# Optimization experiments

Measured on AMD Instinct MI355X. Metric: run time of the kernel, lower is better.

Reference implementation:

```python
"""Hybrid streaming-encoder residual block (DEPTH layers).

Each layer = [parallel-branch token-mixer sub-layer] + [SwiGLU channel-mixer sub-layer].
Both sub-layers use sandwich RMSNorm (pre and post) and adaLN shift/scale/gate
modulation computed from the per-sequence conditioning vector c.
Token-mixer branches (run on the same normalised, modulated input):
  A) Griffin recurrent branch: causal width-4 depthwise conv -> RG-LRU scan, times GeLU gate branch
  B) multi-scale causal pooling (windows 2/4/8/16 over 4 channel groups, PoolFormer pool-minus-identity)
Each branch is projected to D_MODEL, merged by per-channel sigmoid gates computed from the input,
then one output projection.
Inputs: x (BATCH, SEQ, D_MODEL), c (BATCH, D_MODEL), per-layer parameters with leading DEPTH axis.
Output: (BATCH, SEQ, D_MODEL).
"""
import jax, jax.numpy as jnp
from jax import lax

D_MODEL = 4096
BATCH = 2
SEQ = 8192
DEPTH = 1


RMS_EPS = 1e-6
LRU_WIDTH = D_MODEL
LRU_HEADS = 16
LRU_HEAD_DIM = LRU_WIDTH // LRU_HEADS
CONV_WIDTH = 4
LRU_C = 8.0
POOL_WINDOWS = (2, 4, 8, 16)
POOL_GROUPS = len(POOL_WINDOWS)
POOL_WIDTH = D_MODEL
POOL_GROUP_DIM = POOL_WIDTH // POOL_GROUPS
N_BRANCHES = 2
IN_WIDTH = 2 * LRU_WIDTH + POOL_WIDTH + N_BRANCHES * D_MODEL
D_FF = -(-8 * D_MODEL // (3 * 256)) * 256
N_MOD = 6


def _rmsnorm(x, g):
    x32 = x.astype(jnp.float32)
    y = x32 * lax.rsqrt(jnp.mean(x32 * x32, axis=-1, keepdims=True) + RMS_EPS)
    return y.astype(x.dtype) * g


def _modulate(u, shift, scale):
    return u * (1 + scale[:, None, :]) + shift[:, None, :]


def _causal_depthwise_conv(x, w, b):
    S = x.shape[1]
    xp = jnp.pad(x, ((0, 0), (CONV_WIDTH - 1, 0), (0, 0)))
    y = b
    for k in range(CONV_WIDTH):
        y = y + w[k] * xp[:, k:k + S]
    return y


def _block_diag_linear(x, w, b):
    B, S, _ = x.shape
    xh = x.reshape(B, S, LRU_HEADS, LRU_HEAD_DIM)
    return jnp.einsum('bshi,hij->bshj', xh, w).reshape(B, S, LRU_WIDTH) + b


def _rg_lru(x, w_a, b_a, w_x, b_x, lam):
    B, S, _ = x.shape
    r = jax.nn.sigmoid(_block_diag_linear(x, w_a, b_a).astype(jnp.float32))
    i = jax.nn.sigmoid(_block_diag_linear(x, w_x, b_x).astype(jnp.float32))
    log_a = -LRU_C * r * jax.nn.softplus(-lam.astype(jnp.float32))
    a = jnp.exp(log_a)
    u = jnp.sqrt(-jnp.expm1(2.0 * log_a)) * (i * x.astype(jnp.float32))

    def step(h, inp):
        a_t, u_t = inp
        h = a_t * h + u_t
        return h, h

    h0 = jnp.zeros((B, LRU_WIDTH), jnp.float32)
    _, hs = lax.scan(step, h0, (jnp.swapaxes(a, 0, 1), jnp.swapaxes(u, 0, 1)))
    return jnp.swapaxes(hs, 0, 1).astype(x.dtype)


def _multiscale_pool(p, pool_w, pool_scale):
    B, S, _ = p.shape
    p32 = p.astype(jnp.float32).reshape(B, S, POOL_GROUPS, POOL_GROUP_DIM)
    cs = jnp.cumsum(p32, axis=1)
    t = jnp.arange(S)
    outs = []
    for g, w in enumerate(POOL_WINDOWS):
        csg = cs[:, :, g]
        prev = jnp.pad(csg, ((0, 0), (w, 0), (0, 0)))[:, :S]
        cnt = jnp.minimum(t + 1, w).astype(jnp.float32)[None, :, None]
        outs.append((csg - prev) / cnt)
    pooled = (jnp.stack(outs, axis=2) - p32).astype(p.dtype)
    mixed = jnp.einsum('bsgi,gij->bsgj', pooled, pool_w).reshape(B, S, POOL_WIDTH)
    return mixed * pool_scale


def _normal(k, shape, fan_in):
    return jax.random.normal(k, shape, jnp.float32) * (fan_in ** -0.5)


def setup_inputs(seed: int = 0) -> dict:
    key = jax.random.key(seed)
    ks = jax.random.split(key, 24)
    L = DEPTH
    u = jax.random.uniform(ks[11], (L, LRU_WIDTH), jnp.float32, 0.9, 0.999)
    a0 = u ** (1.0 / LRU_C)
    lru_lambda = jnp.log(a0) - jnp.log1p(-a0)
    return {
        "x": jax.random.normal(ks[0], (BATCH, SEQ, D_MODEL), jnp.float32),
        "c": jax.random.normal(ks[1], (BATCH, D_MODEL), jnp.float32),
        "w_ada": _normal(ks[2], (L, D_MODEL, N_MOD * D_MODEL), D_MODEL),
        "b_ada": 0.02 * jax.random.normal(ks[3], (L, N_MOD * D_MODEL), jnp.float32),
        "g_mix_pre": 1.0 + 0.05 * jax.random.normal(ks[4], (L, D_MODEL), jnp.float32),
        "g_mix_post": 1.0 + 0.05 * jax.random.normal(ks[5], (L, D_MODEL), jnp.float32),
        "w_in": _normal(ks[6], (L, D_MODEL, IN_WIDTH), D_MODEL),
        "conv_w": _normal(ks[7], (L, CONV_WIDTH, LRU_WIDTH), CONV_WIDTH),
        "conv_b": 0.02 * jax.random.normal(ks[8], (L, LRU_WIDTH), jnp.float32),
        "w_rg_a": _normal(ks[9], (L, LRU_HEADS, LRU_HEAD_DIM, LRU_HEAD_DIM), LRU_HEAD_DIM),
        "b_rg_a": 0.02 * jax.random.normal(ks[10], (L, LRU_WIDTH), jnp.float32),
        "w_rg_x": _normal(ks[12], (L, LRU_HEADS, LRU_HEAD_DIM, LRU_HEAD_DIM), LRU_HEAD_DIM),
        "b_rg_x": 0.02 * jax.random.normal(ks[13], (L, LRU_WIDTH), jnp.float32),
        "lru_lambda": lru_lambda,
        "pool_w": _normal(ks[14], (L, POOL_GROUPS, POOL_GROUP_DIM, POOL_GROUP_DIM), POOL_GROUP_DIM),
        "pool_scale": 1.0 + 0.1 * jax.random.normal(ks[15], (L, POOL_WIDTH), jnp.float32),
        "w_branch_lru": _normal(ks[16], (L, LRU_WIDTH, D_MODEL), LRU_WIDTH),
        "w_branch_pool": _normal(ks[17], (L, POOL_WIDTH, D_MODEL), POOL_WIDTH),
        "w_o": _normal(ks[18], (L, D_MODEL, D_MODEL), D_MODEL),
        "g_ffn_pre": 1.0 + 0.05 * jax.random.normal(ks[19], (L, D_MODEL), jnp.float32),
        "g_ffn_post": 1.0 + 0.05 * jax.random.normal(ks[20], (L, D_MODEL), jnp.float32),
        "w_gate_up": _normal(ks[21], (L, D_MODEL, 2 * D_FF), D_MODEL),
        "w_down": _normal(ks[22], (L, D_FF, D_MODEL), D_FF),
    }


def reference(x, c, w_ada, b_ada, g_mix_pre, g_mix_post, w_in, conv_w, conv_b,
              w_rg_a, b_rg_a, w_rg_x, b_rg_x, lru_lambda, pool_w, pool_scale,
              w_branch_lru, w_branch_pool, w_o, g_ffn_pre, g_ffn_post, w_gate_up, w_down):
    splits = [LRU_WIDTH, 2 * LRU_WIDTH, 2 * LRU_WIDTH + POOL_WIDTH,
              2 * LRU_WIDTH + POOL_WIDTH + D_MODEL]
    c_act = jax.nn.silu(c)
    for l in range(DEPTH):
        mod = c_act @ w_ada[l] + b_ada[l]
        sh_m, sc_m, gt_m, sh_f, sc_f, gt_f = jnp.split(mod, N_MOD, axis=-1)

        u = _modulate(_rmsnorm(x, g_mix_pre[l]), sh_m, sc_m)
        proj = u @ w_in[l]
        xr, gr, xp, m_lru, m_pool = jnp.split(proj, splits, axis=-1)
        xr = _causal_depthwise_conv(xr, conv_w[l], conv_b[l])
        y_lru = _rg_lru(xr, w_rg_a[l], b_rg_a[l], w_rg_x[l], b_rg_x[l], lru_lambda[l]) * jax.nn.gelu(gr)
        y_pool = _multiscale_pool(xp, pool_w[l], pool_scale[l])
        merged = (jax.nn.sigmoid(m_lru) * (y_lru @ w_branch_lru[l])
                  + jax.nn.sigmoid(m_pool) * (y_pool @ w_branch_pool[l]))
        y = merged @ w_o[l]
        x = x + gt_m[:, None, :] * _rmsnorm(y, g_mix_post[l])

        u = _modulate(_rmsnorm(x, g_ffn_pre[l]), sh_f, sc_f)
        gate, up = jnp.split(u @ w_gate_up[l], 2, axis=-1)
        y = (jax.nn.silu(gate) * up) @ w_down[l]
        x = x + gt_f[:, None, :] * _rmsnorm(y, g_ffn_post[l])
    return x
```

## Files before the change

### kernel.hip

```cpp
#include <hip/hip_runtime.h>
#include <cstdio>
#include <cstdint>

#ifndef MK_N_LAUNCHES
#define MK_N_LAUNCHES 1
#endif

namespace pg8 {
#define PG8_LAS __attribute__((address_space(3)))
typedef unsigned short bf16_t;
typedef short bf16x8 __attribute__((ext_vector_type(8)));
typedef float f32x4 __attribute__((ext_vector_type(4)));
typedef unsigned u32x4 __attribute__((ext_vector_type(4)));
typedef unsigned u32x2 __attribute__((ext_vector_type(2)));
constexpr int BM = 256, BK = 64, HALF = 128, HTB = HALF * BK * 2  , STAGE_BYTES = 8 * HTB, NXCD = 8, WGM = 8;

__host__ __device__ __forceinline__ int lds_byte(int r, int c) { const int st = (r >> 4) * 2 + (c >> 5), rr = r & 15, cc = c & 31, ob = rr * 64 + cc * 2; return st * 1024 + (ob ^ (((ob >> 9) & 1) << 5)); }
__host__ __device__ __forceinline__ void stage_rc(int b, int& R, int& C) { const int st = b / 1024, sb = b % 1024, swz = sb ^ (((sb >> 9) & 1) << 5); R = (st >> 1) * 16 + swz / 64; C = (st & 1) * 32 + (swz % 64) / 2; }
__host__ __device__ __forceinline__ int perm32(int rho) { const int n = rho >> 4, i = rho & 15; return 8 * (i >> 2) + 4 * n + (i & 3); }

struct Unit { int pm, pn; };
struct Gemm { const bf16_t* A; const bf16_t* Bt; int M, N, K, lda, ldb, agshift; };

struct StaticOrder {
    int nM, nN, nwg, G, c;
    __host__ __device__ void init(int M, int N, int G_, int c_) { nM = M / BM; nN = N / BM; nwg = nM * nN; G = G_; c = c_; }
    __host__ __device__ bool next(int i, Unit& u) const {
        const long L = (long)i * G + c; if (L >= nwg) return false;
        int wgid = (int)L; { const int q = nwg / NXCD, r = nwg % NXCD, xcd = wgid % NXCD, off = wgid / NXCD; wgid = (xcd < r ? xcd * (q + 1) : r * (q + 1) + (xcd - r) * q) + off; }
        const int nig = WGM * nN, gid = wgid / nig, fm = gid * WGM, gsz = (nM - fm) < WGM ? (nM - fm) : WGM;
        u.pm = fm + ((wgid % nig) % gsz); u.pn = (wgid % nig) / gsz; return true;
    }
    __device__ __forceinline__ void a_ready(const Unit&) const {}
    __device__ __forceinline__ void done(const Unit&) const {}
};

struct FixedOrder : StaticOrder {
    __host__ __device__ bool next(int i, Unit& u) const { const bool ok = StaticOrder::next(i, u); u.pm = 0; u.pn = 0; return ok; }
};
__device__ __forceinline__ unsigned cvt_pk_bf16(float lo, float hi) { unsigned r; asm volatile("v_cvt_pk_bf16_f32 %0, %1, %2" : "=v"(r) : "v"(lo), "v"(hi)); return r; }
__device__ __forceinline__ float bf_lo(unsigned w) { return __uint_as_float(w << 16); }
__device__ __forceinline__ float bf_hi(unsigned w) { return __uint_as_float(w & 0xffff0000u); }
__device__ __forceinline__ float fast_rcp(float x) { return __builtin_amdgcn_rcpf(x); }
__device__ __forceinline__ float fast_exp(float x) { return __builtin_amdgcn_exp2f(x * 1.44269504088896f); }
__device__ __forceinline__ float sigmoidf_(float x) { return fast_rcp(1.0f + fast_exp(-x)); }
__device__ __forceinline__ float siluf_(float x) { return x * sigmoidf_(x); }
__device__ __forceinline__ float gelu_tanh_(float x) { const float z = 1.5957691216057308f * (x + 0.044715f * x * x * x); return x * sigmoidf_(z); }

struct EpiPlain {
    static constexpr bool PERM = true;
    bf16_t* O; int ldc;
    __device__ __forceinline__ void operator()(const f32x4 (&acc)[2][2][4][2], const Unit& u, int wr, int wc, int fr, int fq) const {
        const int row0 = u.pm * BM + wr * 64 + fr, col0 = u.pn * BM + wc * 32 + 8 * fq;
#pragma unroll
        for (int ai = 0; ai < 2; ++ai)
#pragma unroll
            for (int m = 0; m < 4; ++m) { bf16_t* rowp = O + (size_t)(row0 + ai * HALF + m * 16) * ldc + col0;
#pragma unroll
                for (int bj = 0; bj < 2; ++bj) { const f32x4 v0 = acc[ai][bj][m][0], v1 = acc[ai][bj][m][1];
                    u32x4 w; w.x = cvt_pk_bf16(v0[0], v0[1]); w.y = cvt_pk_bf16(v0[2], v0[3]); w.z = cvt_pk_bf16(v1[0], v1[1]); w.w = cvt_pk_bf16(v1[2], v1[3]);
                    *(u32x4*)(rowp + bj * HALF) = w; } }
    }
};
struct EpiScale {
    static constexpr bool PERM = true;
    bf16_t* O; int ldc; const float* scale;
    __device__ __forceinline__ void operator()(const f32x4 (&acc)[2][2][4][2], const Unit& u, int wr, int wc, int fr, int fq) const {
        const int row0 = u.pm * BM + wr * 64 + fr, col0 = u.pn * BM + wc * 32 + 8 * fq;
        f32x4 sv[2][2];
#pragma unroll
        for (int bj = 0; bj < 2; ++bj)
#pragma unroll
            for (int n = 0; n < 2; ++n) sv[bj][n] = *(const f32x4*)(scale + col0 + bj * HALF + 4 * n);
#pragma unroll
        for (int ai = 0; ai < 2; ++ai)
#pragma unroll
            for (int m = 0; m < 4; ++m) { bf16_t* rowp = O + (size_t)(row0 + ai * HALF + m * 16) * ldc + col0;
#pragma unroll
                for (int bj = 0; bj < 2; ++bj) { const f32x4 v0 = acc[ai][bj][m][0] * sv[bj][0], v1 = acc[ai][bj][m][1] * sv[bj][1];
                    u32x4 w; w.x = cvt_pk_bf16(v0[0], v0[1]); w.y = cvt_pk_bf16(v0[2], v0[3]); w.z = cvt_pk_bf16(v1[0], v1[1]); w.w = cvt_pk_bf16(v1[2], v1[3]);
                    *(u32x4*)(rowp + bj * HALF) = w; } }
    }
};
template <bool ADD> struct EpiGate {
    static constexpr bool PERM = true;
    bf16_t* O; int ldc; const bf16_t* Gt; int ldg;
    __device__ __forceinline__ void operator()(const f32x4 (&acc)[2][2][4][2], const Unit& u, int wr, int wc, int fr, int fq) const {
        const int row0 = u.pm * BM + wr * 64 + fr, col0 = u.pn * BM + wc * 32 + 8 * fq;
#pragma unroll
        for (int ai = 0; ai < 2; ++ai)
#pragma unroll
            for (int m = 0; m < 4; ++m) { const size_t row = (size_t)(row0 + ai * HALF + m * 16); bf16_t* rowp = O + row * ldc + col0; const bf16_t* gp = Gt + row * ldg + col0;
#pragma unroll
                for (int bj = 0; bj < 2; ++bj) { const u32x4 g = *(const u32x4*)(gp + bj * HALF); const f32x4 v0 = acc[ai][bj][m][0], v1 = acc[ai][bj][m][1];
                    float o[8];
                    o[0] = sigmoidf_(bf_lo(g.x)) * v0[0]; o[1] = sigmoidf_(bf_hi(g.x)) * v0[1]; o[2] = sigmoidf_(bf_lo(g.y)) * v0[2]; o[3] = sigmoidf_(bf_hi(g.y)) * v0[3];
                    o[4] = sigmoidf_(bf_lo(g.z)) * v1[0]; o[5] = sigmoidf_(bf_hi(g.z)) * v1[1]; o[6] = sigmoidf_(bf_lo(g.w)) * v1[2]; o[7] = sigmoidf_(bf_hi(g.w)) * v1[3];
                    if (ADD) { const u32x4 p = *(const u32x4*)(rowp + bj * HALF);
                        o[0] += bf_lo(p.x); o[1] += bf_hi(p.x); o[2] += bf_lo(p.y); o[3] += bf_hi(p.y); o[4] += bf_lo(p.z); o[5] += bf_hi(p.z); o[6] += bf_lo(p.w); o[7] += bf_hi(p.w); }
                    u32x4 w; w.x = cvt_pk_bf16(o[0], o[1]); w.y = cvt_pk_bf16(o[2], o[3]); w.z = cvt_pk_bf16(o[4], o[5]); w.w = cvt_pk_bf16(o[6], o[7]);
                    *(u32x4*)(rowp + bj * HALF) = w; }
                asm volatile("" ::: "memory"); }
    }
};
struct EpiSwiglu {
    static constexpr bool PERM = true;
    bf16_t* O; int ldc;
    __device__ __forceinline__ void operator()(const f32x4 (&acc)[2][2][4][2], const Unit& u, int wr, int wc, int fr, int fq) const {
        const int row0 = u.pm * BM + wr * 64 + fr, col0 = u.pn * HALF + wc * 32 + 8 * fq;
#pragma unroll
        for (int ai = 0; ai < 2; ++ai)
#pragma unroll
            for (int m = 0; m < 4; ++m) { bf16_t* rowp = O + (size_t)(row0 + ai * HALF + m * 16) * ldc + col0;
                const f32x4 g0 = acc[ai][0][m][0], g1 = acc[ai][0][m][1], u0 = acc[ai][1][m][0], u1 = acc[ai][1][m][1];
                u32x4 w; w.x = cvt_pk_bf16(siluf_(g0[0]) * u0[0], siluf_(g0[1]) * u0[1]); w.y = cvt_pk_bf16(siluf_(g0[2]) * u0[2], siluf_(g0[3]) * u0[3]);
                w.z = cvt_pk_bf16(siluf_(g1[0]) * u1[0], siluf_(g1[1]) * u1[1]); w.w = cvt_pk_bf16(siluf_(g1[2]) * u1[2], siluf_(g1[3]) * u1[3]);
                *(u32x4*)rowp = w; }
    }
};
struct EpiRg {
    static constexpr bool PERM = false;
    const bf16_t* XC; unsigned* AU; const float* b_a; const float* b_x; const float* sp8; int ldx;
    __device__ __forceinline__ void operator()(const f32x4 (&acc)[2][2][4][2], const Unit& u, int wr, int wc, int fr, int fq) const {
        const int row0 = u.pm * BM + wr * 64 + fr, chb = u.pn * HALF + wc * 32 + 4 * fq;
#pragma unroll
        for (int n = 0; n < 2; ++n) { const int ch = chb + 16 * n;
            const f32x4 ba = *(const f32x4*)(b_a + ch), bx = *(const f32x4*)(b_x + ch), sp = *(const f32x4*)(sp8 + ch);
#pragma unroll
            for (int ai = 0; ai < 2; ++ai)
#pragma unroll
                for (int m = 0; m < 4; ++m) { const size_t row = (size_t)(row0 + ai * HALF + m * 16);
                    const u32x2 xw = *(const u32x2*)(XC + row * ldx + ch);
                    const float xv[4] = {bf_lo(xw.x), bf_hi(xw.x), bf_lo(xw.y), bf_hi(xw.y)};
                    const f32x4 rp = acc[ai][0][m][n] + ba, ip = acc[ai][1][m][n] + bx;
                    unsigned w[4];
#pragma unroll
                    for (int j = 0; j < 4; ++j) { const float r = sigmoidf_(rp[j]), ig = sigmoidf_(ip[j]); const float la = sp[j] * r, x2 = la + la;
                        const float poly = x2 * (1.0f + x2 * (0.5f + x2 * (0.16666667f + x2 * (0.041666668f + x2 * (0.0083333338f + x2 * 0.0013888889f)))));
                        const float em1 = (x2 > -0.25f) ? poly : (fast_exp(x2) - 1.0f);
                        const float mult = __builtin_sqrtf(fmaxf(-em1, 0.0f));
                        w[j] = cvt_pk_bf16(la, mult * ig * xv[j]); }
                    u32x4 o; o.x = w[0]; o.y = w[1]; o.z = w[2]; o.w = w[3];
                    *(u32x4*)(AU + row * ldx + ch) = o;
                    asm volatile("" ::: "memory"); __builtin_amdgcn_sched_barrier(0); } }
    }
};

template <class Epi, class Sched, bool ALIGN_EPI = false, bool SP2 = false>
__device__ __forceinline__ void gemm_phase(PG8_LAS unsigned char* lds, const Gemm g, const Sched& S, const Epi& E) {
    const int tid = threadIdx.x, wid = __builtin_amdgcn_readfirstlane(tid >> 6), lane = tid & 63, wr = wid >> 2, wc = wid & 3, fr = lane & 15, fq = lane >> 4;
    const int K = g.K, nt = K / BK;
    unsigned voffA[2], voffB[2];
#pragma unroll
    for (int i = 0; i < 2; ++i) { int R, C; stage_rc(tid * 16 + i * 8192, R, C); const int Rb = Epi::PERM ? ((R & ~31) + perm32(R & 31)) : R;
        voffA[i] = (unsigned)(R * g.lda + C) * 2u; voffB[i] = (unsigned)(Rb * g.ldb + C) * 2u; }
    const size_t kstep = (size_t)(BK * 2);
    const size_t hstepA = (size_t)HALF * g.lda * 2, hstepB = (size_t)HALF * g.ldb * 2;
    const size_t tstepA = 2 * hstepA, tstepB = 2 * hstepB;
    const unsigned ldsw = (unsigned)wid * 1024u;
    const int aoff = lds_byte(wr * 64 + fr, fq * 8), boff = lds_byte(wc * 32 + fr, fq * 8);
#define PG8_SA(b, h) (((b) * 2 + (h)) * HTB)
#define PG8_SB(b, h) ((4 + (b) * 2 + (h)) * HTB)
#define PG8_STAGE(bufoff, gbase, voff) do { _Pragma("unroll") for (int _i = 0; _i < 2; ++_i) \
        __builtin_amdgcn_global_load_lds((const unsigned*)((const char*)(gbase) + (voff)[_i]), (PG8_LAS unsigned*)(lds + (bufoff) + ldsw + _i * 8192), 16, 0, 0); } while (0)
#define PG8_LDA(dst, b, h) do { _Pragma("unroll") for (int m = 0; m < 4; ++m) _Pragma("unroll") for (int k = 0; k < 2; ++k) dst[m][k] = *(const PG8_LAS bf16x8*)(lds + PG8_SA(b, h) + aoff + m * 2048 + k * 1024); } while (0)
#define PG8_LDB(dst, b, h) do { _Pragma("unroll") for (int n = 0; n < 2; ++n) _Pragma("unroll") for (int k = 0; k < 2; ++k) dst[n][k] = *(const PG8_LAS bf16x8*)(lds + PG8_SB(b, h) + boff + n * 2048 + k * 1024); } while (0)
#define PG8_MMA(ai, bj, At, Bt) do { __builtin_amdgcn_s_setprio(1); _Pragma("unroll") for (int m = 0; m < 4; ++m) _Pragma("unroll") for (int n = 0; n < 2; ++n) _Pragma("unroll") for (int k = 0; k < 2; ++k) \
        acc[ai][bj][m][n] = __builtin_amdgcn_mfma_f32_16x16x32_bf16(Bt[n][k], At[m][k], acc[ai][bj][m][n], 0, 0, 0); __builtin_amdgcn_s_setprio(0); } while (0)
#define PG8_WAIT_V(n) asm volatile("s_waitcnt vmcnt(" #n ")" ::: "memory")
#define PG8_WAIT_L(n) asm volatile("s_waitcnt lgkmcnt(" #n ")" ::: "memory")
#define PG8_BAR __builtin_amdgcn_s_barrier()
#define PG8_SCHED __builtin_amdgcn_sched_barrier(0)
#define PG8_ABASE(u) ((const char*)g.A + (size_t)(u).pm * tstepA + (size_t)((u).pn >> g.agshift) * (size_t)K * 2)
#define PG8_BBASE(u) ((const char*)g.Bt + (size_t)(u).pn * tstepB)
    Unit cur, nxt; int ui = 0;
    if (!S.next(0, cur)) return;
    f32x4 acc[2][2][4][2];
#pragma unroll
    for (int a = 0; a < 2; ++a)
#pragma unroll
        for (int b = 0; b < 2; ++b)
#pragma unroll
            for (int m = 0; m < 4; ++m)
#pragma unroll
                for (int n = 0; n < 2; ++n) acc[a][b][m][n] = (f32x4){0.f, 0.f, 0.f, 0.f};
    bf16x8 At[4][2], B0[2][2], B1[2][2];
    const char* cA = PG8_ABASE(cur); const char* cB = PG8_BBASE(cur);
    S.a_ready(cur);
    if constexpr (SP2) {
        PG8_STAGE(PG8_SB(0, 0), cB, voffB); PG8_STAGE(PG8_SB(0, 1), cB + hstepB, voffB); PG8_STAGE(PG8_SA(0, 0), cA, voffA); PG8_STAGE(PG8_SA(0, 1), cA + hstepA, voffA);
        if (wr == 1) PG8_BAR;
        PG8_WAIT_V(2); PG8_BAR;
        PG8_STAGE(PG8_SB(1, 0), cB + kstep, voffB); PG8_STAGE(PG8_SA(1, 0), cA + kstep, voffA); PG8_STAGE(PG8_SB(1, 1), cB + hstepB + kstep, voffB);
        PG8_WAIT_V(6); PG8_BAR;
    } else {
        PG8_STAGE(PG8_SB(0, 0), cB, voffB); PG8_STAGE(PG8_SA(0, 0), cA, voffA); PG8_STAGE(PG8_SB(0, 1), cB + hstepB, voffB); PG8_STAGE(PG8_SA(0, 1), cA + hstepA, voffA);
        if (wr == 1) PG8_BAR;
        PG8_WAIT_V(4); PG8_BAR;
        PG8_STAGE(PG8_SB(1, 0), cB + kstep, voffB); PG8_STAGE(PG8_SA(1, 0), cA + kstep, voffA); PG8_STAGE(PG8_SB(1, 1), cB + hstepB + kstep, voffB);
        PG8_WAIT_V(6); PG8_BAR;
    }
    for (;;) {
        const bool has_next = S.next(ui + 1, nxt);
        const char* nA = has_next ? PG8_ABASE(nxt) : cA; const char* nB = has_next ? PG8_BBASE(nxt) : cB;
#pragma unroll 1
        for (int t = 0; t < nt; t += 2) {
            const bool last = (t == nt - 2);
            const char* a1 = cA + (size_t)(t + 1) * kstep;
            const char* a2 = last ? nA : cA + (size_t)(t + 2) * kstep; const char* b2 = last ? nB : cB + (size_t)(t + 2) * kstep;
            const char* a3 = a2 + kstep; const char* b3 = b2 + kstep;
            if (last && has_next) S.a_ready(nxt);
            if constexpr (SP2) {
            PG8_LDB(B0, 0, 0); PG8_LDB(B1, 0, 1); PG8_SCHED; PG8_LDA(At, 0, 0); PG8_STAGE(PG8_SA(1, 1), a1 + hstepA, voffA);
            PG8_WAIT_V(8); PG8_WAIT_L(0); PG8_BAR; PG8_MMA(0, 0, At, B0); PG8_MMA(0, 1, At, B1); PG8_BAR; PG8_SCHED;
            PG8_LDA(At, 0, 1); PG8_STAGE(PG8_SB(0, 0), b2, voffB); PG8_STAGE(PG8_SB(0, 1), b2 + hstepB, voffB); PG8_STAGE(PG8_SA(0, 0), a2, voffA);
            PG8_WAIT_V(8); PG8_WAIT_L(0); PG8_BAR; PG8_MMA(1, 0, At, B0); PG8_MMA(1, 1, At, B1); PG8_BAR; PG8_SCHED;
            PG8_LDB(B0, 1, 0); PG8_LDB(B1, 1, 1); PG8_SCHED; PG8_LDA(At, 1, 0); PG8_STAGE(PG8_SA(0, 1), a2 + hstepA, voffA);
            PG8_WAIT_V(8); PG8_WAIT_L(0); PG8_BAR; PG8_MMA(0, 0, At, B0); PG8_MMA(0, 1, At, B1); PG8_BAR; PG8_SCHED;
            PG8_LDA(At, 1, 1); PG8_STAGE(PG8_SB(1, 0), b3, voffB); PG8_STAGE(PG8_SB(1, 1), b3 + hstepB, voffB); PG8_STAGE(PG8_SA(1, 0), a3, voffA);
            PG8_WAIT_V(8); PG8_WAIT_L(0); PG8_BAR; PG8_MMA(1, 0, At, B0); PG8_MMA(1, 1, At, B1); PG8_BAR; PG8_SCHED;
            } else {
            PG8_LDB(B0, 0, 0); PG8_SCHED; PG8_LDA(At, 0, 0); PG8_STAGE(PG8_SA(1, 1), a1 + hstepA, voffA);
            PG8_WAIT_L(8); PG8_BAR; PG8_WAIT_L(0); PG8_MMA(0, 0, At, B0); PG8_BAR; PG8_SCHED;
            PG8_LDB(B1, 0, 1); PG8_STAGE(PG8_SB(0, 0), b2, voffB);
            PG8_BAR; PG8_WAIT_L(0); PG8_MMA(0, 1, At, B1); PG8_BAR;
            PG8_LDA(At, 0, 1); PG8_STAGE(PG8_SA(0, 0), a2, voffA);
            PG8_BAR; PG8_WAIT_L(0); PG8_MMA(1, 0, At, B0); PG8_BAR; PG8_SCHED;
            PG8_STAGE(PG8_SB(0, 1), b2 + hstepB, voffB);
            PG8_WAIT_V(6); PG8_BAR; PG8_MMA(1, 1, At, B1); PG8_BAR;
            PG8_LDB(B0, 1, 0); PG8_SCHED; PG8_LDA(At, 1, 0); PG8_STAGE(PG8_SA(0, 1), a2 + hstepA, voffA);
            PG8_WAIT_L(8); PG8_BAR; PG8_WAIT_L(0); PG8_MMA(0, 0, At, B0); PG8_BAR; PG8_SCHED;
            PG8_LDB(B1, 1, 1); PG8_STAGE(PG8_SB(1, 0), b3, voffB);
            PG8_BAR; PG8_WAIT_L(0); PG8_MMA(0, 1, At, B1); PG8_BAR;
            PG8_LDA(At, 1, 1); PG8_STAGE(PG8_SA(1, 0), a3, voffA);
            PG8_BAR; PG8_WAIT_L(0); PG8_MMA(1, 0, At, B0); PG8_BAR; PG8_SCHED;
            PG8_STAGE(PG8_SB(1, 1), b3 + hstepB, voffB);
            PG8_WAIT_V(6); PG8_BAR; PG8_MMA(1, 1, At, B1); PG8_BAR;
            }
        }
        if constexpr (ALIGN_EPI) { if (wr == 0) PG8_BAR; }
        E(acc, cur, wr, wc, fr, fq); S.done(cur);
        if (!has_next) break;
#pragma unroll
        for (int a = 0; a < 2; ++a)
#pragma unroll
            for (int b = 0; b < 2; ++b)
#pragma unroll
                for (int m = 0; m < 4; ++m)
#pragma unroll
                    for (int n = 0; n < 2; ++n) acc[a][b][m][n] = (f32x4){0.f, 0.f, 0.f, 0.f};
        cur = nxt; cA = nA; cB = nB; ++ui;
        if constexpr (ALIGN_EPI) { if (wr == 1) PG8_BAR; }
    }
    PG8_WAIT_V(0);
    if constexpr (!ALIGN_EPI) { if (wr == 0) PG8_BAR; }
    PG8_BAR;
#undef PG8_SA
#undef PG8_SB
#undef PG8_STAGE
#undef PG8_LDA
#undef PG8_LDB
#undef PG8_MMA
#undef PG8_WAIT_V
#undef PG8_WAIT_L
#undef PG8_BAR
#undef PG8_SCHED
#undef PG8_ABASE
#undef PG8_BBASE
}
}

constexpr int NWAVES = 8;
constexpr int N_LAUNCHES = MK_N_LAUNCHES;
constexpr int NPH = 13;
constexpr int BATCH = 2, SEQ = 8192, D = 4096, M = BATCH * SEQ;
constexpr int NIN = 5 * D;
constexpr int DFF = 11008, NGU = 2 * DFF;
constexpr int NMOD = 6 * D;
constexpr int HEADS = 16, HD = 256, PGRP = 4, PGD = 1024;
constexpr float RMS_EPS = 1e-6f;
constexpr int SCAN_T = 128, SCAN_NC = SEQ / SCAN_T;

constexpr size_t MiB = 1u << 20;
constexpr size_t WS_CTL = 0, CTL_ZERO_BYTES = 1 * MiB;
constexpr size_t WS_MOD = 1 * MiB;
constexpr size_t WS_SP8 = WS_MOD + 256 * 1024;
constexpr size_t WS_CP = WS_MOD + 512 * 1024;
constexpr size_t WS_WRG = 2 * MiB;
constexpr size_t WS_WPOOL = 6 * MiB;
constexpr size_t WS_WBL = 14 * MiB;
constexpr size_t WS_WBP = 46 * MiB;
constexpr size_t WS_WO = 78 * MiB;
constexpr size_t WS_WIN = 110 * MiB;
constexpr size_t WS_XC = 110 * MiB;
constexpr size_t WS_MERGED = 110 * MiB;
constexpr size_t WS_SCANC = 240 * MiB;
constexpr size_t WS_U = 270 * MiB;
constexpr size_t WS_POOLED = 270 * MiB;
constexpr size_t WS_PROJ = 398 * MiB;
constexpr size_t WS_WGU = 398 * MiB;
constexpr size_t WS_WDN = 570 * MiB;
constexpr size_t WS_H = 656 * MiB;
constexpr size_t WS_AU = 1038 * MiB;
constexpr size_t WS_Y = 1038 * MiB;
constexpr size_t WS_Y2 = 1166 * MiB;
constexpr size_t WS_YL = 1294 * MiB;
constexpr size_t WS_X1B = 1294 * MiB;
constexpr size_t WS_YP = 1422 * MiB;
constexpr size_t WS_END = 1550 * MiB;
static_assert(WS_WIN + (size_t)NIN * D * 2 <= WS_U && WS_SCANC + 4 * MiB <= WS_U && WS_XC + (size_t)M * D * 2 <= WS_SCANC, "ws map 1");
static_assert(WS_U + (size_t)M * D * 2 <= WS_PROJ && WS_PROJ + (size_t)M * NIN * 2 <= WS_AU, "ws map 2");
static_assert(WS_WGU + (size_t)NGU * D * 2 <= WS_WDN && WS_WDN + (size_t)D * DFF * 2 <= WS_H && WS_H + (size_t)M * DFF * 2 <= WS_AU, "ws map 3");
static_assert(WS_AU + (size_t)M * D * 4 <= WS_YL && WS_Y2 + (size_t)M * D * 2 <= WS_YL && WS_YP + (size_t)M * D * 2 <= WS_END, "ws map 4");
constexpr int CW_TMO = 0;
constexpr int CW_BAR = 4096;

constexpr int RING_OFF = 0, RING_BYTES = 131072;
constexpr int LDSCTL_OFF = RING_BYTES, MISC_OFF = LDSCTL_OFF + 320;
constexpr int LDS_BYTES = 147456;
static_assert(MISC_OFF + 128 <= LDS_BYTES, "LDS map");

#define GAS __attribute__((address_space(1)))
#define LAS __attribute__((address_space(3)))
typedef unsigned short bf16;
typedef unsigned v4u __attribute__((ext_vector_type(4)));
typedef unsigned v2u __attribute__((ext_vector_type(2)));
typedef float f32x4 __attribute__((ext_vector_type(4)));
typedef float f32x2 __attribute__((ext_vector_type(2)));
typedef GAS unsigned gu32;
#define RLX_AGENT __ATOMIC_RELAXED, __HIP_MEMORY_SCOPE_AGENT
#define LDS_WAIT() asm volatile("s_waitcnt lgkmcnt(0)" ::: "memory")
#define VM_WAIT() asm volatile("s_waitcnt vmcnt(0)" ::: "memory")
using pg8::cvt_pk_bf16; using pg8::bf_lo; using pg8::bf_hi;

#define XB_TMO      128
#define XB_XCNT(j)  (256  + 64 * (j))
#define XB_XSUB(j)  (1280 + 64 * (j))
#define XB_XGEN(j)  (2304 + 64 * (j))
#define XB_TOP      3328
#define XB_TOPGEN   3392
#define XCD_BAR_WORDS 3456
#define XB_SPIN_CAP (1u << 18)

__device__ __forceinline__ unsigned xb_ld(unsigned* p)              { return __hip_atomic_load(p, __ATOMIC_RELAXED, __HIP_MEMORY_SCOPE_AGENT); }
__device__ __forceinline__ unsigned xb_add(unsigned* p, unsigned v) { return __hip_atomic_fetch_add(p, v, __ATOMIC_RELAXED, __HIP_MEMORY_SCOPE_AGENT); }
__device__ __forceinline__ unsigned xb_xcc_id() { return (unsigned)__builtin_amdgcn_s_getreg((3 << 11) | 20) & 0xFu; }
#define XB_SPIN(cond, bar) do { unsigned _sp = 0; while (cond) { __builtin_amdgcn_s_sleep(1); \
    if ((++_sp & 255u) == 0u) { if (xb_ld(&(bar)[XB_TMO])) break; if (_sp > XB_SPIN_CAP) { atomicAdd(&(bar)[XB_TMO], 1u); break; } } } } while (0)

struct XcdBarrier {
    unsigned* bar; unsigned x;
    volatile LAS unsigned* st;
};
__device__ __forceinline__ XcdBarrier xcd_barrier_post(unsigned* bar, volatile LAS unsigned* st) {
    XcdBarrier b; b.bar = bar; b.x = xb_xcc_id(); b.st = st;
    if (threadIdx.x == 0) (void)xb_add(&bar[XB_XCNT(b.x)], 1u);
    return b;
}
__device__ __forceinline__ void xcd_barrier_complete(unsigned* bar, unsigned x, unsigned& nloc, unsigned& nx) {
    const unsigned G = gridDim.x * gridDim.y * gridDim.z;
    unsigned sum, cnt, mine, sp = 0u;
    for (;;) {
        sum = 0u; cnt = 0u; mine = 0u;
#pragma unroll
        for (unsigned j = 0; j < 16; ++j) { const unsigned c = xb_ld(&bar[XB_XCNT(j)]); sum += c; cnt += (c > 0u) ? 1u : 0u; mine = (j == x) ? c : mine; }
        if (sum == G) break;
        __builtin_amdgcn_s_sleep(1);
        if ((++sp & 255u) == 0u) { if (xb_ld(&bar[XB_TMO])) break; if (sp > XB_SPIN_CAP) { atomicAdd(&bar[XB_TMO], 1u); break; } }
    }
    nloc = mine > 0u ? mine : 1u; nx = cnt > 0u ? cnt : 1u;
}
__device__ __forceinline__ void xcd_barrier(const XcdBarrier& b) {
    asm volatile("s_waitcnt vmcnt(0)" ::: "memory");
    __syncthreads();
    if (threadIdx.x == 0) {
        unsigned* bar = b.bar;
        __builtin_amdgcn_s_waitcnt(0);
        unsigned nloc = b.st[0], nx = b.st[1];
        if (nloc == 0u) { xcd_barrier_complete(bar, b.x, nloc, nx); b.st[0] = nloc; b.st[1] = nx; }
        const unsigned old = xb_add(&bar[XB_XSUB(b.x)], 1u);
        const unsigned gen = old / nloc;
        if (old + 1u == (gen + 1u) * nloc) {
            __builtin_amdgcn_fence(__ATOMIC_RELEASE, "agent");
            asm volatile("s_waitcnt vmcnt(0)" ::: "memory");
            const unsigned og = xb_add(&bar[XB_TOP], 1u);
            const unsigned tg = og / nx;
            if (og + 1u == (tg + 1u) * nx) xb_add(&bar[XB_TOPGEN], 1u);
            else XB_SPIN(xb_ld(&bar[XB_TOPGEN]) == tg, bar);
            __builtin_amdgcn_fence(__ATOMIC_ACQUIRE, "agent");
            xb_add(&bar[XB_XGEN(b.x)], 1u);
            asm volatile("s_waitcnt vmcnt(0)" ::: "memory");
        } else {
            XB_SPIN(xb_ld(&bar[XB_XGEN(b.x)]) == gen, bar);
            __builtin_amdgcn_fence(__ATOMIC_ACQUIRE, "agent");
            asm volatile("s_waitcnt vmcnt(0)" ::: "memory");
        }
    }
    __syncthreads();
}

__device__ __forceinline__ float wave_sum(float v) {
#pragma unroll
    for (int o = 1; o < 64; o <<= 1) v += __shfl_xor(v, o);
    return v;
}
__device__ __forceinline__ float dot4(f32x4 a) { return (a.x * a.x + a.y * a.y) + (a.z * a.z + a.w * a.w); }

#ifndef FAKEQ
#define FAKEQ 0
#endif
__device__ __forceinline__ float fq8(float v, float inv, float sc) { float q = __builtin_rintf(v * inv); q = fminf(fmaxf(q, -127.f), 127.f); return q * sc; }
__device__ __forceinline__ void transpose_item(const float* W, int N, bf16* WT, int ldk, int k0, int n0, int drow0, LAS float* scr, int lane, const unsigned* cmax = nullptr) {
#pragma unroll 8
    for (int i = 0; i < 32; ++i) { const int kk = 2 * i + (lane >> 5); scr[kk * 33 + (lane & 31)] = W[(size_t)(k0 + kk) * N + n0 + (lane & 31)]; }
    LDS_WAIT(); asm volatile("" ::: "memory");
    const int c = lane & 7;
#pragma unroll
    for (int j = 0; j < 4; ++j) { const int n = (lane >> 3) + 8 * j; const LAS float* s = scr + (8 * c) * 33 + n;
        v4u o;
        if (cmax) { const float am = fmaxf(__uint_as_float(cmax[n0 + n]), 1e-30f), sc = am * (1.0f / 127.0f), inv = 127.0f / am;
            o.x = cvt_pk_bf16(fq8(s[0 * 33], inv, sc), fq8(s[1 * 33], inv, sc)); o.y = cvt_pk_bf16(fq8(s[2 * 33], inv, sc), fq8(s[3 * 33], inv, sc));
            o.z = cvt_pk_bf16(fq8(s[4 * 33], inv, sc), fq8(s[5 * 33], inv, sc)); o.w = cvt_pk_bf16(fq8(s[6 * 33], inv, sc), fq8(s[7 * 33], inv, sc)); }
        else { o.x = cvt_pk_bf16(s[0 * 33], s[1 * 33]); o.y = cvt_pk_bf16(s[2 * 33], s[3 * 33]); o.z = cvt_pk_bf16(s[4 * 33], s[5 * 33]); o.w = cvt_pk_bf16(s[6 * 33], s[7 * 33]); }
        *(v4u*)(WT + (size_t)(drow0 + n) * ldk + k0 + 8 * c) = o; }
    LDS_WAIT(); asm volatile("" ::: "memory");
}
template <int DMAP>
__device__ __forceinline__ void transpose_matrix(const float* W, int K, int N, bf16* WT, int ldk, int drow_off, LAS float* scr, int lane, int gw, int NGW, int& itbase, const unsigned* cmax = nullptr) {
    const int nblk = N / 32, nitems = (K / 64) * nblk;
    int it = gw - (itbase % NGW); if (it < 0) it += NGW;
    for (; it < nitems; it += NGW) {
        const int kb = it / nblk, nb = it % nblk, n0 = 32 * nb;
        int drow;
        if (DMAP == 1) { const int isup = n0 >= DFF ? 1 : 0, j = n0 - isup * DFF; drow = (j >> 7) * 256 + isup * 128 + (j & 127); }
        else drow = n0;
        transpose_item(W, N, WT, ldk, 64 * kb, n0, drow_off + drow, scr, lane, cmax);
    }
    itbase += nitems;
}

__device__ __forceinline__ void col_amax(const float* W, int K, int N, unsigned* cmax, int gtid, int gthreads) {
    const int ng = N / 4, nks = K / 256;
    for (int it = gtid; it < ng * nks; it += gthreads) { const int cgp = it % ng, ks = it / ng;
        const float* p = W + (size_t)ks * 256 * N + cgp * 4; f32x4 m = {0.f, 0.f, 0.f, 0.f};
#pragma unroll 8
        for (int k = 0; k < 256; ++k) { const f32x4 w = *(const f32x4*)(p + (size_t)k * N); m.x = fmaxf(m.x, fabsf(w.x)); m.y = fmaxf(m.y, fabsf(w.y)); m.z = fmaxf(m.z, fabsf(w.z)); m.w = fmaxf(m.w, fabsf(w.w)); }
        atomicMax(cmax + cgp * 4 + 0, __float_as_uint(m.x)); atomicMax(cmax + cgp * 4 + 1, __float_as_uint(m.y)); atomicMax(cmax + cgp * 4 + 2, __float_as_uint(m.z)); atomicMax(cmax + cgp * 4 + 3, __float_as_uint(m.w)); }
}
__device__ __forceinline__ void unpack4(const v2u q, float (&f)[4]) { f[0] = bf_lo(q.x); f[1] = bf_hi(q.x); f[2] = bf_lo(q.y); f[3] = bf_hi(q.y); }
template <int W>
__device__ __forceinline__ void conv_pool_chunk(const bf16* PROJ, bf16* XC, bf16* POOLED, const float* conv_w, const float* conv_b, int chunk, int ch0) {
    float cw[4][4], cb[4];
#pragma unroll
    for (int k = 0; k < 4; ++k) { const f32x4 a = *(const f32x4*)(conv_w + k * D + ch0); cw[k][0] = a.x; cw[k][1] = a.y; cw[k][2] = a.z; cw[k][3] = a.w; }
    { const f32x4 a = *(const f32x4*)(conv_b + ch0); cb[0] = a.x; cb[1] = a.y; cb[2] = a.z; cb[3] = a.w; }
    const size_t row0 = (size_t)chunk * 64; const int t0 = (int)(row0 % SEQ);
    const bf16* pr = PROJ + row0 * NIN + ch0;
    float cx[4][4];
    v2u ph[W];
    float s[4];
#pragma unroll
    for (int j = 0; j < 4; ++j) s[j] = 0.f;
#pragma unroll
    for (int q = 0; q < 4; ++q)
#pragma unroll
        for (int j = 0; j < 4; ++j) cx[q][j] = 0.f;
#pragma unroll
    for (int q = 0; q < W; ++q) ph[q] = (v2u){0u, 0u};
    if (t0 > 0) {
#pragma unroll
        for (int q = 1; q <= 3; ++q) { const v2u x = *(const v2u*)(pr - (ptrdiff_t)q * NIN); unpack4(x, cx[(64 - q) & 3]); }
#pragma unroll
        for (int q = 1; q < W; ++q) { const v2u x = *(const v2u*)(pr + 2 * D - (ptrdiff_t)q * NIN); ph[(64 - q) & (W - 1)] = x; float f[4]; unpack4(x, f);
#pragma unroll
            for (int j = 0; j < 4; ++j) s[j] += f[j]; }
    }
    const bf16* p = pr; bf16* xo = XC + row0 * D + ch0; bf16* po = POOLED + row0 * D + ch0;
#pragma unroll 1
    for (int rb = 0; rb < 4; ++rb) {
#pragma unroll
        for (int rr = 0; rr < 16; ++rr) { const int r = rb * 16 + rr;
            const v2u xn = *(const v2u*)p; const v2u pn = *(const v2u*)(p + 2 * D);
            float xf[4]; unpack4(xn, xf);
            float a[4];
#pragma unroll
            for (int j = 0; j < 4; ++j) a[j] = cb[j] + cw[0][j] * cx[(rr + 1) & 3][j] + cw[1][j] * cx[(rr + 2) & 3][j] + cw[2][j] * cx[(rr + 3) & 3][j] + cw[3][j] * xf[j];
#pragma unroll
            for (int j = 0; j < 4; ++j) cx[rr & 3][j] = xf[j];
            { v2u o; o.x = cvt_pk_bf16(a[0], a[1]); o.y = cvt_pk_bf16(a[2], a[3]); *(v2u*)xo = o; }
            float pf[4], of[4]; unpack4(pn, pf); unpack4(ph[rr & (W - 1)], of);
            ph[rr & (W - 1)] = pn;
            const int t = t0 + r; const int cnt = (t + 1 < W) ? (t + 1) : W; const float inv = 1.0f / (float)cnt;
#pragma unroll
            for (int j = 0; j < 4; ++j) { s[j] += pf[j] - of[j]; a[j] = s[j] * inv - pf[j]; }
            { v2u o; o.x = cvt_pk_bf16(a[0], a[1]); o.y = cvt_pk_bf16(a[2], a[3]); *(v2u*)po = o; }
            p += NIN; xo += D; po += D;
            if ((rr & 7) == 7) asm volatile("" ::: "memory");
        }
    }
}

struct Args { const float* in[23]; float* out; unsigned char* ws; int ph_lo, ph_hi, li, pad; };

__global__ void __launch_bounds__(NWAVES * 64, 2) fwd_kernel(Args args) {
    extern __shared__ __attribute__((aligned(16))) unsigned char lds_raw[];
    LAS unsigned char* lds = (LAS unsigned char*)lds_raw;
    volatile LAS unsigned* MISC = (volatile LAS unsigned*)(lds + MISC_OFF);
    const int tid = threadIdx.x, lane = tid & 63, wave = __builtin_amdgcn_readfirstlane(tid >> 6);
    const int G = gridDim.x; const int bx = blockIdx.x; const int vcu = (G % 8 == 0) ? (bx % 8) * (G / 8) + bx / 8 : bx;
    unsigned char* ws = args.ws;
    gu32* ctl = (gu32*)(ws + WS_CTL);
    const float* x = args.in[0]; const float* cvec = args.in[1]; const float* w_ada = args.in[2]; const float* b_ada = args.in[3];
    const float* g_mix_pre = args.in[4]; const float* g_mix_post = args.in[5]; const float* w_in = args.in[6]; const float* conv_w = args.in[7]; const float* conv_b = args.in[8];
    const float* w_rg_a = args.in[9]; const float* b_rg_a = args.in[10]; const float* w_rg_x = args.in[11]; const float* b_rg_x = args.in[12]; const float* lam = args.in[13];
    const float* pool_w = args.in[14]; const float* pool_scale = args.in[15]; const float* w_bl = args.in[16]; const float* w_bp = args.in[17]; const float* w_o = args.in[18];
    const float* g_ffn_pre = args.in[19]; const float* g_ffn_post = args.in[20]; const float* w_gu = args.in[21]; const float* w_dn = args.in[22];
    float* out = args.out;
    float* mod = (float*)(ws + WS_MOD); float* sp8 = (float*)(ws + WS_SP8);
    bf16* Wrg_t = (bf16*)(ws + WS_WRG); bf16* Wpool_t = (bf16*)(ws + WS_WPOOL); bf16* Wbl_t = (bf16*)(ws + WS_WBL); bf16* Wbp_t = (bf16*)(ws + WS_WBP); bf16* Wo_t = (bf16*)(ws + WS_WO);
    bf16* Win_t = (bf16*)(ws + WS_WIN); bf16* Wgu_t = (bf16*)(ws + WS_WGU); bf16* Wdn_t = (bf16*)(ws + WS_WDN);
    bf16* U = (bf16*)(ws + WS_U); bf16* PROJ = (bf16*)(ws + WS_PROJ); bf16* XC = (bf16*)(ws + WS_XC); bf16* POOLED = (bf16*)(ws + WS_POOLED);
    unsigned* AU = (unsigned*)(ws + WS_AU); float* SCP = (float*)(ws + WS_SCANC); float* SCH = SCP + BATCH * SCAN_NC * D;
    bf16* YL = (bf16*)(ws + WS_YL); bf16* YP = (bf16*)(ws + WS_YP); bf16* MERGED = (bf16*)(ws + WS_MERGED); bf16* Y = (bf16*)(ws + WS_Y); bf16* Y2 = (bf16*)(ws + WS_Y2); bf16* H = (bf16*)(ws + WS_H); bf16* X1B = (bf16*)(ws + WS_X1B);

    for (int u = tid; u < (LDS_BYTES - LDSCTL_OFF) / 4; u += NWAVES * 64) ((LAS unsigned*)(lds + LDSCTL_OFF))[u] = 0u;
    __syncthreads();
    XcdBarrier bar; bar.bar = (unsigned*)(ctl + CW_BAR) + args.li * XCD_BAR_WORDS; bar.x = 0; bar.st = nullptr;
    if (N_LAUNCHES != NPH) bar = xcd_barrier_post((unsigned*)(ctl + CW_BAR) + args.li * XCD_BAR_WORDS, MISC + 8);
#define GRID_BAR() do { if (N_LAUNCHES != NPH) xcd_barrier(bar); } while (0)
    const int lo = args.ph_lo, hi = args.ph_hi;
#ifndef PH_MASK
#define PH_MASK 0x1fff
#endif
#define IN(k) (((PH_MASK >> (k)) & 1) && lo <= (k) && (k) < hi)
#ifndef DUP_MASK
#define DUP_MASK 0

#endif
#define DUP(k) ((DUP_MASK >> (k)) & 1)
#define REP(k) _Pragma("unroll 1") for (int rep_ = 0; rep_ < DUP(k) + 1; ++rep_)
#define BOTH(k) (IN(k) && IN((k) + 1))
    const int gw = vcu * NWAVES + wave, NGW = G * NWAVES;
    unsigned* cmax_in = (unsigned*)(ws + 512 * 1024); unsigned* cmax_gu = (unsigned*)(ws + 640 * 1024);

    if (IN(0)) REP(0) {
#if FAKEQ
        col_amax(w_in, D, NIN, cmax_in, bx * NWAVES * 64 + tid, G * NWAVES * 64); col_amax(w_gu, D, NGU, cmax_gu, bx * NWAVES * 64 + tid, G * NWAVES * 64);
#endif
        {
            LAS float* cact = (LAS float*)lds; LAS float* red = (LAS float*)(lds + 32768);
            for (int i = tid; i < BATCH * D; i += NWAVES * 64) { const float v = cvec[i]; cact[i] = pg8::siluf_(v); }
            __syncthreads();
            const int cg = tid % 24, kg = tid / 24;
            for (int g = vcu; g < NMOD / 96; g += G) {
                if (kg < 21) {
                    f32x4 a0 = {0.f, 0.f, 0.f, 0.f}, a1 = {0.f, 0.f, 0.f, 0.f};
                    const float* wp = w_ada + (size_t)g * 96 + cg * 4;
#pragma unroll 8
                    for (int k = kg; k < D; k += 21) { const f32x4 w = *(const f32x4*)(wp + (size_t)k * NMOD); const float c0 = cact[k], c1 = cact[D + k]; a0 += w * c0; a1 += w * c1; }
                    LAS float* rp = red + (kg * 24 + cg) * 8;
                    rp[0] = a0.x; rp[1] = a0.y; rp[2] = a0.z; rp[3] = a0.w; rp[4] = a1.x; rp[5] = a1.y; rp[6] = a1.z; rp[7] = a1.w;
                }
                __syncthreads();
                if (tid < 192) { const int cgo = tid >> 3, r = tid & 7, b = r >> 2, j = r & 3; float s = 0.f;
#pragma unroll
                    for (int q = 0; q < 21; ++q) s += red[(q * 24 + cgo) * 8 + r];
                    const int n = g * 96 + cgo * 4 + j; mod[b * NMOD + n] = s + b_ada[n]; }
                __syncthreads();
            }
        }
        for (int i = bx * NWAVES * 64 + tid; i < D; i += G * NWAVES * 64) { const float l = lam[i]; sp8[i] = -8.0f * log1pf(expf(-l)); }
        {
            LAS float* scr = (LAS float*)(lds + wave * 16384);
            int itbase = 0;
#if !FAKEQ
            transpose_matrix<0>(w_in, D, NIN, Win_t, D, 0, scr, lane, gw, NGW, itbase);
#endif
            for (int h = 0; h < HEADS; ++h) {
                const int nblk = HD / 32, nitems = (HD / 64) * nblk * 2;
                int it = gw - (itbase % NGW); if (it < 0) it += NGW;
                for (; it < nitems; it += NGW) { const int which = it / ((HD / 64) * nblk), r = it % ((HD / 64) * nblk), kb = r / nblk, nb = r % nblk, n0 = 32 * nb;
                    const float* W = (which ? w_rg_x : w_rg_a) + (size_t)h * HD * HD;
                    transpose_item(W, HD, Wrg_t, HD, 64 * kb, n0, h * 512 + (n0 >> 7) * 256 + which * 128 + (n0 & 127), scr, lane); }
                itbase += nitems;
            }
            for (int gi = 0; gi < PGRP; ++gi) transpose_matrix<0>(pool_w + (size_t)gi * PGD * PGD, PGD, PGD, Wpool_t, PGD, gi * PGD, scr, lane, gw, NGW, itbase);
            transpose_matrix<0>(w_bl, D, D, Wbl_t, D, 0, scr, lane, gw, NGW, itbase);
            transpose_matrix<0>(w_bp, D, D, Wbp_t, D, 0, scr, lane, gw, NGW, itbase);
            transpose_matrix<0>(w_o, D, D, Wo_t, D, 0, scr, lane, gw, NGW, itbase);
        }
        if (BOTH(0)) GRID_BAR();
    }

    if (IN(1)) REP(1) {
#if FAKEQ
        { LAS float* scr = (LAS float*)(lds + wave * 16384); int itbase = 0; transpose_matrix<0>(w_in, D, NIN, Win_t, D, 0, scr, lane, gw, NGW, itbase, cmax_in); }
        __syncthreads();
#endif
        LAS float* cA = (LAS float*)lds; LAS float* cB = cA + D;
        int cur_b = -1;
        for (int chunk = vcu; chunk < M / 64; chunk += G) {
            const int b = chunk / (SEQ / 64);
            if (b != cur_b) { __syncthreads();
                for (int i = tid; i < D; i += NWAVES * 64) { cA[i] = g_mix_pre[i] * (1.0f + mod[b * NMOD + 1 * D + i]); cB[i] = mod[b * NMOD + 0 * D + i]; }
                __syncthreads(); cur_b = b; }
            for (int r = wave; r < 64; r += NWAVES) { const size_t row = (size_t)chunk * 64 + r;
                const f32x4* xr = (const f32x4*)(x + row * D) + lane;
                f32x4 v[16]; float s = 0.f;
#pragma unroll
                for (int j = 0; j < 16; ++j) { v[j] = xr[64 * j]; s += dot4(v[j]); }
                const float rstd = 1.0f / sqrtf(wave_sum(s) * (1.0f / D) + RMS_EPS);
                v2u* o8 = (v2u*)(U + row * D) + lane;
#if FAKEQ
                float am = 0.f;
#pragma unroll
                for (int j = 0; j < 16; ++j) { const f32x4 a = ((const LAS f32x4*)cA)[lane + 64 * j], bb = ((const LAS f32x4*)cB)[lane + 64 * j]; v[j] = v[j] * rstd * a + bb;
                    am = fmaxf(fmaxf(am, fmaxf(fabsf(v[j].x), fabsf(v[j].y))), fmaxf(fabsf(v[j].z), fabsf(v[j].w))); }
#pragma unroll
                for (int o = 1; o < 64; o <<= 1) am = fmaxf(am, __shfl_xor(am, o));
                am = fmaxf(am, 1e-30f); const float qs = am * (1.0f / 127.0f), qi = 127.0f / am;
#pragma unroll
                for (int j = 0; j < 16; ++j) { v2u w; w.x = cvt_pk_bf16(fq8(v[j].x, qi, qs), fq8(v[j].y, qi, qs)); w.y = cvt_pk_bf16(fq8(v[j].z, qi, qs), fq8(v[j].w, qi, qs)); o8[64 * j] = w; }
#else
#pragma unroll
                for (int j = 0; j < 16; ++j) { const f32x4 a = ((const LAS f32x4*)cA)[lane + 64 * j], bb = ((const LAS f32x4*)cB)[lane + 64 * j]; const f32x4 o = v[j] * rstd * a + bb;
                    v2u w; w.x = cvt_pk_bf16(o.x, o.y); w.y = cvt_pk_bf16(o.z, o.w); o8[64 * j] = w; }
#endif
            }
        }
        if (BOTH(1)) GRID_BAR();
    }

    if (IN(2)) {
#define P2_BODY do { pg8::Gemm g{U, Win_t, M, NIN, D, D, D, 30}; pg8::StaticOrder S; S.init(M, NIN, G, bx); \
        pg8::EpiPlain E{PROJ, NIN}; \
        pg8::gemm_phase<pg8::EpiPlain, pg8::StaticOrder, true, true>(lds + RING_OFF, g, S, E); } while (0)
        P2_BODY; if (DUP(2)) { P2_BODY; }
#ifdef PROBE_FIXED
        { pg8::Gemm g{U, Win_t, M, NIN, D, D, D, 30}; pg8::FixedOrder S; S.init(M, NIN, G, bx);
          pg8::EpiPlain E{(bf16*)(ws + WS_AU), NIN};
          pg8::gemm_phase<pg8::EpiPlain, pg8::FixedOrder, true, true>(lds + RING_OFF, g, S, E); }
#endif
        if (BOTH(2)) GRID_BAR();
    }

    if (IN(3)) REP(3) {
        for (int id = gw; id < (M / 64) * 16; id += NGW) { const int chunk = id >> 4, cgp = id & 15, ch0 = cgp * 256 + lane * 4;
            switch (cgp >> 2) {
                case 0: conv_pool_chunk<2>(PROJ, XC, POOLED, conv_w, conv_b, chunk, ch0); break;
                case 1: conv_pool_chunk<4>(PROJ, XC, POOLED, conv_w, conv_b, chunk, ch0); break;
                case 2: conv_pool_chunk<8>(PROJ, XC, POOLED, conv_w, conv_b, chunk, ch0); break;
                default: conv_pool_chunk<16>(PROJ, XC, POOLED, conv_w, conv_b, chunk, ch0); break;
            }
        }
        if (BOTH(3)) GRID_BAR();
    }

    if (IN(4)) {
#define P4_BODY do { \
        { pg8::Gemm g{XC, Wrg_t, M, HEADS * 512, HD, D, HD, 1}; pg8::StaticOrder S; S.init(M, HEADS * 512, G, bx); \
          pg8::EpiRg E{XC, AU, b_rg_a, b_rg_x, sp8, D}; \
          pg8::gemm_phase<pg8::EpiRg, pg8::StaticOrder, true, true>(lds + RING_OFF, g, S, E); } \
        { pg8::Gemm g{POOLED, Wpool_t, M, D, PGD, D, PGD, 2}; pg8::StaticOrder S; S.init(M, D, G, bx); \
          pg8::EpiScale E{YP, D, pool_scale}; \
          pg8::gemm_phase<pg8::EpiScale, pg8::StaticOrder, true, true>(lds + RING_OFF, g, S, E); } } while (0)
        P4_BODY; if (DUP(4)) { P4_BODY; }
        if (BOTH(4)) GRID_BAR();
    }

    if (IN(5)) REP(5) {
        for (int id = gw; id < BATCH * SCAN_NC * 16; id += NGW) { const int cgp = id & 15, chunk = (id >> 4) % SCAN_NC, b = id / (16 * SCAN_NC);
            const int ch = cgp * 256 + lane * 4; const size_t row0 = (size_t)b * SEQ + (size_t)chunk * SCAN_T;
            const v4u* p = (const v4u*)(AU + row0 * D + ch);
            float S[4] = {0.f, 0.f, 0.f, 0.f}, h[4] = {0.f, 0.f, 0.f, 0.f};
#pragma unroll 8
            for (int r = 0; r < SCAN_T; ++r) { const v4u w = p[(size_t)r * (D / 4)]; const unsigned ww[4] = {w.x, w.y, w.z, w.w};
#pragma unroll
                for (int j = 0; j < 4; ++j) { const float l = bf_lo(ww[j]), u = bf_hi(ww[j]); h[j] = pg8::fast_exp(l) * h[j] + u; S[j] += l; } }
            const size_t o = ((size_t)(b * SCAN_NC + chunk)) * D + ch;
            *(f32x4*)(SCP + o) = (f32x4){pg8::fast_exp(S[0]), pg8::fast_exp(S[1]), pg8::fast_exp(S[2]), pg8::fast_exp(S[3])}; *(f32x4*)(SCH + o) = (f32x4){h[0], h[1], h[2], h[3]};
        }
        if (BOTH(5)) GRID_BAR();
    }

    if (IN(6)) REP(6) {
        for (int id = gw; id < BATCH * SCAN_NC * 16; id += NGW) { const int cgp = id & 15, chunk = (id >> 4) % SCAN_NC, b = id / (16 * SCAN_NC);
            const int ch = cgp * 256 + lane * 4; const size_t row0 = (size_t)b * SEQ + (size_t)chunk * SCAN_T;
            f32x4 hc = {0.f, 0.f, 0.f, 0.f};
#pragma unroll 8
            for (int c = 0; c < chunk; ++c) { const size_t o = ((size_t)(b * SCAN_NC + c)) * D + ch; const f32x4 P = *(const f32x4*)(SCP + o), Hh = *(const f32x4*)(SCH + o); hc = P * hc + Hh; }
            float h[4] = {hc.x, hc.y, hc.z, hc.w};
            const v4u* p = (const v4u*)(AU + row0 * D + ch); const v2u* gp = (const v2u*)(PROJ + row0 * NIN + D + ch); v2u* yo = (v2u*)(YL + row0 * D + ch);
#pragma unroll 8
            for (int r = 0; r < SCAN_T; ++r) { const v4u w = p[(size_t)r * (D / 4)]; const v2u gq = gp[(size_t)r * (NIN / 4)]; const unsigned ww[4] = {w.x, w.y, w.z, w.w};
                const float gg[4] = {bf_lo(gq.x), bf_hi(gq.x), bf_lo(gq.y), bf_hi(gq.y)}; float y[4];
#pragma unroll
                for (int j = 0; j < 4; ++j) { const float l = bf_lo(ww[j]), u = bf_hi(ww[j]); h[j] = pg8::fast_exp(l) * h[j] + u; y[j] = h[j] * pg8::gelu_tanh_(gg[j]); }
                v2u o; o.x = cvt_pk_bf16(y[0], y[1]); o.y = cvt_pk_bf16(y[2], y[3]); yo[(size_t)r * (D / 4)] = o; }
        }
        if (BOTH(6)) GRID_BAR();
    }

    if (IN(7)) {
#define P7_BODY do { \
        { pg8::Gemm g{YL, Wbl_t, M, D, D, D, D, 30}; pg8::StaticOrder S; S.init(M, D, G, bx); \
          pg8::EpiGate<false> E{MERGED, D, PROJ + 3 * D, NIN}; \
          pg8::gemm_phase<pg8::EpiGate<false>, pg8::StaticOrder, true, true>(lds + RING_OFF, g, S, E); } \
        { pg8::Gemm g{YP, Wbp_t, M, D, D, D, D, 30}; pg8::StaticOrder S; S.init(M, D, G, bx); \
          pg8::EpiGate<true> E{MERGED, D, PROJ + 4 * D, NIN}; \
          pg8::gemm_phase<pg8::EpiGate<true>, pg8::StaticOrder, true, true>(lds + RING_OFF, g, S, E); } } while (0)
        P7_BODY; if (DUP(7)) { P7_BODY; }
        if (BOTH(7)) GRID_BAR();
    }

    if (IN(8)) {
#define P8_BODY do { pg8::Gemm g{MERGED, Wo_t, M, D, D, D, D, 30}; pg8::StaticOrder S; S.init(M, D, G, bx); \
        pg8::EpiPlain E{Y, D}; \
        pg8::gemm_phase<pg8::EpiPlain, pg8::StaticOrder, true, true>(lds + RING_OFF, g, S, E); } while (0)
        P8_BODY; if (DUP(8)) { P8_BODY; }
        if (BOTH(8)) GRID_BAR();
    }

    if (IN(9)) REP(9) {
        {
            LAS float* cG = (LAS float*)lds; LAS float* cA = cG + D; LAS float* cB = cA + D;
            int cur_b = -1;
            for (int chunk = vcu; chunk < M / 64; chunk += G) {
                const int b = chunk / (SEQ / 64);
                if (b != cur_b) { __syncthreads();
                    for (int i = tid; i < D; i += NWAVES * 64) { cG[i] = mod[b * NMOD + 2 * D + i] * g_mix_post[i]; cA[i] = g_ffn_pre[i] * (1.0f + mod[b * NMOD + 4 * D + i]); cB[i] = mod[b * NMOD + 3 * D + i]; }
                    __syncthreads(); cur_b = b; }
                for (int r = wave; r < 64; r += NWAVES) { const size_t row = (size_t)chunk * 64 + r;
                    const f32x4* xr = (const f32x4*)(x + row * D) + lane; const v2u* yr = (const v2u*)(Y + row * D) + lane;
                    f32x4 v[16]; v2u yv[16]; float sy = 0.f;
#pragma unroll
                    for (int j = 0; j < 16; ++j) { v[j] = xr[64 * j]; yv[j] = yr[64 * j]; }
#pragma unroll
                    for (int j = 0; j < 16; ++j) { const f32x4 y = {bf_lo(yv[j].x), bf_hi(yv[j].x), bf_lo(yv[j].y), bf_hi(yv[j].y)}; sy += dot4(y); }
                    const float rstdy = 1.0f / sqrtf(wave_sum(sy) * (1.0f / D) + RMS_EPS);
                    float s1 = 0.f; v2u* orow = (v2u*)(X1B + row * D) + lane;
#pragma unroll
                    for (int j = 0; j < 16; ++j) { const f32x4 y = {bf_lo(yv[j].x), bf_hi(yv[j].x), bf_lo(yv[j].y), bf_hi(yv[j].y)}; const f32x4 gq = ((const LAS f32x4*)cG)[lane + 64 * j];
                        v[j] = v[j] + gq * (y * rstdy); s1 += dot4(v[j]); v2u w; w.x = cvt_pk_bf16(v[j].x, v[j].y); w.y = cvt_pk_bf16(v[j].z, v[j].w); orow[64 * j] = w; }
                    const float rstd1 = 1.0f / sqrtf(wave_sum(s1) * (1.0f / D) + RMS_EPS);
                    v2u* o8 = (v2u*)(U + row * D) + lane;
#if FAKEQ
                    float am = 0.f;
#pragma unroll
                    for (int j = 0; j < 16; ++j) { const f32x4 a = ((const LAS f32x4*)cA)[lane + 64 * j], bb = ((const LAS f32x4*)cB)[lane + 64 * j]; v[j] = v[j] * rstd1 * a + bb;
                        am = fmaxf(fmaxf(am, fmaxf(fabsf(v[j].x), fabsf(v[j].y))), fmaxf(fabsf(v[j].z), fabsf(v[j].w))); }
#pragma unroll
                    for (int o = 1; o < 64; o <<= 1) am = fmaxf(am, __shfl_xor(am, o));
                    am = fmaxf(am, 1e-30f); const float qs = am * (1.0f / 127.0f), qi = 127.0f / am;
#pragma unroll
                    for (int j = 0; j < 16; ++j) { v2u w; w.x = cvt_pk_bf16(fq8(v[j].x, qi, qs), fq8(v[j].y, qi, qs)); w.y = cvt_pk_bf16(fq8(v[j].z, qi, qs), fq8(v[j].w, qi, qs)); o8[64 * j] = w; }
#else
#pragma unroll
                    for (int j = 0; j < 16; ++j) { const f32x4 a = ((const LAS f32x4*)cA)[lane + 64 * j], bb = ((const LAS f32x4*)cB)[lane + 64 * j]; const f32x4 o = v[j] * rstd1 * a + bb;
                        v2u w; w.x = cvt_pk_bf16(o.x, o.y); w.y = cvt_pk_bf16(o.z, o.w); o8[64 * j] = w; }
#endif
                }
            }
        }
        __syncthreads();
        {
            LAS float* scr = (LAS float*)(lds + wave * 16384);
            int itbase = 0;
#if FAKEQ
            transpose_matrix<1>(w_gu, D, NGU, Wgu_t, D, 0, scr, lane, gw, NGW, itbase, cmax_gu);
#else
            transpose_matrix<1>(w_gu, D, NGU, Wgu_t, D, 0, scr, lane, gw, NGW, itbase);
#endif
            transpose_matrix<0>(w_dn, DFF, D, Wdn_t, DFF, 0, scr, lane, gw, NGW, itbase);
        }
        if (BOTH(9)) GRID_BAR();
    }

    if (IN(10)) {
#define P10_BODY do { pg8::Gemm g{U, Wgu_t, M, NGU, D, D, D, 30}; pg8::StaticOrder S; S.init(M, NGU, G, bx); \
        pg8::EpiSwiglu E{H, DFF}; \
        pg8::gemm_phase<pg8::EpiSwiglu, pg8::StaticOrder, true, true>(lds + RING_OFF, g, S, E); } while (0)
        P10_BODY; if (DUP(10)) { P10_BODY; }
        if (BOTH(10)) GRID_BAR();
    }

    if (IN(11)) {
#define P11_BODY do { pg8::Gemm g{H, Wdn_t, M, D, DFF, DFF, DFF, 30}; pg8::StaticOrder S; S.init(M, D, G, bx); \
        pg8::EpiPlain E{Y2, D}; \
        pg8::gemm_phase<pg8::EpiPlain, pg8::StaticOrder, true, true>(lds + RING_OFF, g, S, E); } while (0)
        P11_BODY; if (DUP(11)) { P11_BODY; }
        if (BOTH(11)) GRID_BAR();
    }

    if (IN(12)) {
        LAS float* cG = (LAS float*)lds;
        int cur_b = -1;
        for (int chunk = vcu; chunk < M / 64; chunk += G) {
            const int b = chunk / (SEQ / 64);
            if (b != cur_b) { __syncthreads();
                for (int i = tid; i < D; i += NWAVES * 64) cG[i] = mod[b * NMOD + 5 * D + i] * g_ffn_post[i];
                __syncthreads(); cur_b = b; }
            for (int r = wave; r < 64; r += NWAVES) { const size_t row = (size_t)chunk * 64 + r;
                f32x4* xr = (f32x4*)(out + row * D) + lane; const v2u* yr = (const v2u*)(Y2 + row * D) + lane; const v2u* x1r = (const v2u*)(X1B + row * D) + lane;
                f32x4 v[16]; v2u yv[16]; float sy = 0.f;
#pragma unroll
                for (int j = 0; j < 16; ++j) { const v2u q = x1r[64 * j]; v[j] = (f32x4){bf_lo(q.x), bf_hi(q.x), bf_lo(q.y), bf_hi(q.y)}; yv[j] = yr[64 * j]; }
#pragma unroll
                for (int j = 0; j < 16; ++j) { const f32x4 y = {bf_lo(yv[j].x), bf_hi(yv[j].x), bf_lo(yv[j].y), bf_hi(yv[j].y)}; sy += dot4(y); }
                const float rstdy = 1.0f / sqrtf(wave_sum(sy) * (1.0f / D) + RMS_EPS);
#pragma unroll
                for (int j = 0; j < 16; ++j) { const f32x4 y = {bf_lo(yv[j].x), bf_hi(yv[j].x), bf_lo(yv[j].y), bf_hi(yv[j].y)}; const f32x4 gq = ((const LAS f32x4*)cG)[lane + 64 * j];
                    xr[64 * j] = v[j] + gq * (y * rstdy); }
            }
        }
    }
#undef IN
#undef BOTH
#undef GRID_BAR
}

extern "C" void kernel_launch(void* const* d_in, const int* in_sizes, int n_in, void* d_out, int out_size, void* d_ws, size_t ws_size, hipStream_t stream) {
    static int grid = 0;
    if (grid == 0) {
        if (n_in != 23 || in_sizes[0] != M * D || out_size != M * D || ws_size < WS_END) {
            fprintf(stderr, "kernel_launch: built for 23 inputs, x/out of %d floats, >= %zu bytes of workspace; got n_in %d, in0 %d, out %d, ws %zu; nothing launched\n", M * D, (size_t)WS_END, n_in, n_in > 0 ? in_sizes[0] : -1, out_size, ws_size);
            grid = -1; return; }
        int dev = 0, cus = 0, per_cu = 0;
        if (hipGetDevice(&dev) != hipSuccess || hipDeviceGetAttribute(&cus, hipDeviceAttributeMultiprocessorCount, dev) != hipSuccess) { fprintf(stderr, "kernel_launch: device query failed\n"); grid = -1; return; }
        if (hipFuncSetAttribute((const void*)fwd_kernel, hipFuncAttributeMaxDynamicSharedMemorySize, LDS_BYTES) != hipSuccess) { fprintf(stderr, "kernel_launch: hipFuncSetAttribute failed\n"); grid = -1; return; }
        if (hipOccupancyMaxActiveBlocksPerMultiprocessor(&per_cu, (const void*)fwd_kernel, NWAVES * 64, LDS_BYTES) != hipSuccess || per_cu < 1)
            fprintf(stderr, "kernel_launch: note: occupancy query reports %d workgroups per CU\n", per_cu);
        (void)hipGetLastError();
        grid = cus;
    }
    if (grid < 0) return;
    if (hipMemsetAsync((char*)d_ws + WS_CTL, 0, CTL_ZERO_BYTES, stream) != hipSuccess) { fprintf(stderr, "kernel_launch: memset failed\n"); return; }
    Args a{};
    for (int i = 0; i < 23; ++i) a.in[i] = (const float*)d_in[i];
    a.out = (float*)d_out; a.ws = (unsigned char*)d_ws; a.pad = 0;
    for (int li = 0; li < N_LAUNCHES; ++li) {
        a.ph_lo = (N_LAUNCHES == NPH) ? li : (li * NPH) / N_LAUNCHES; a.ph_hi = (N_LAUNCHES == NPH) ? li + 1 : ((li + 1) * NPH) / N_LAUNCHES; a.li = li;
        hipLaunchKernelGGL(fwd_kernel, dim3(grid), dim3(NWAVES * 64), LDS_BYTES, stream, a);
        const hipError_t le = hipPeekAtLastError();
        if (le != hipSuccess) { fprintf(stderr, "kernel_launch: launch %d failed: %s\n", li, hipGetErrorName(le)); break; }
    }
}
```

Measured before the change: 8.066 ms.

## Batch epilogue/scan loads, finer row slots, move down-proj transpose into GEMM tail

Hoists global loads in the gated and RG-LRU GEMM epilogues, the conv/pool chunk and the LRU scan into register batches ahead of compute, so more memory requests are in flight. Row-wise norm phases now hand out 8-row slots (one row per wave) instead of 64-row chunks, for finer load balance across workgroups. The down-projection weight transpose moves into the idle workgroups of the tail wave of the gate/up GEMM when that GEMM's tile count does not divide the grid evenly. Dead FAKEQ and probe code is removed. The extra register buffers raise register pressure and may lower occupancy.

```diff
diff --git a/kernel.hip b/kernel.hip
--- a/kernel.hip
+++ b/kernel.hip
@@ -35,9 +35,6 @@
     __device__ __forceinline__ void done(const Unit&) const {}
 };
 
-struct FixedOrder : StaticOrder {
-    __host__ __device__ bool next(int i, Unit& u) const { const bool ok = StaticOrder::next(i, u); u.pm = 0; u.pn = 0; return ok; }
-};
 __device__ __forceinline__ unsigned cvt_pk_bf16(float lo, float hi) { unsigned r; asm volatile("v_cvt_pk_bf16_f32 %0, %1, %2" : "=v"(r) : "v"(lo), "v"(hi)); return r; }
 __device__ __forceinline__ float bf_lo(unsigned w) { return __uint_as_float(w << 16); }
 __device__ __forceinline__ float bf_hi(unsigned w) { return __uint_as_float(w & 0xffff0000u); }
@@ -88,19 +85,26 @@
     __device__ __forceinline__ void operator()(const f32x4 (&acc)[2][2][4][2], const Unit& u, int wr, int wc, int fr, int fq) const {
         const int row0 = u.pm * BM + wr * 64 + fr, col0 = u.pn * BM + wc * 32 + 8 * fq;
 #pragma unroll
-        for (int ai = 0; ai < 2; ++ai)
-#pragma unroll
-            for (int m = 0; m < 4; ++m) { const size_t row = (size_t)(row0 + ai * HALF + m * 16); bf16_t* rowp = O + row * ldc + col0; const bf16_t* gp = Gt + row * ldg + col0;
-#pragma unroll
-                for (int bj = 0; bj < 2; ++bj) { const u32x4 g = *(const u32x4*)(gp + bj * HALF); const f32x4 v0 = acc[ai][bj][m][0], v1 = acc[ai][bj][m][1];
+        for (int ai = 0; ai < 2; ++ai) {
+            u32x4 g[4][2], p[4][2];
+#pragma unroll
+            for (int m = 0; m < 4; ++m) { const size_t row = (size_t)(row0 + ai * HALF + m * 16);
+#pragma unroll
+                for (int bj = 0; bj < 2; ++bj) { g[m][bj] = *(const u32x4*)(Gt + row * ldg + col0 + bj * HALF); if (ADD) p[m][bj] = *(const u32x4*)(O + row * ldc + col0 + bj * HALF); } }
+            asm volatile("" ::: "memory");
+#pragma unroll
+            for (int m = 0; m < 4; ++m) { const size_t row = (size_t)(row0 + ai * HALF + m * 16); bf16_t* rowp = O + row * ldc + col0;
+#pragma unroll
+                for (int bj = 0; bj < 2; ++bj) { const u32x4 gg = g[m][bj]; const f32x4 v0 = acc[ai][bj][m][0], v1 = acc[ai][bj][m][1];
                     float o[8];
-                    o[0] = sigmoidf_(bf_lo(g.x)) * v0[0]; o[1] = sigmoidf_(bf_hi(g.x)) * v0[1]; o[2] = sigmoidf_(bf_lo(g.y)) * v0[2]; o[3] = sigmoidf_(bf_hi(g.y)) * v0[3];
-                    o[4] = sigmoidf_(bf_lo(g.z)) * v1[0]; o[5] = sigmoidf_(bf_hi(g.z)) * v1[1]; o[6] = sigmoidf_(bf_lo(g.w)) * v1[2]; o[7] = sigmoidf_(bf_hi(g.w)) * v1[3];
-                    if (ADD) { const u32x4 p = *(const u32x4*)(rowp + bj * HALF);
-                        o[0] += bf_lo(p.x); o[1] += bf_hi(p.x); o[2] += bf_lo(p.y); o[3] += bf_hi(p.y); o[4] += bf_lo(p.z); o[5] += bf_hi(p.z); o[6] += bf_lo(p.w); o[7] += bf_hi(p.w); }
+                    o[0] = sigmoidf_(bf_lo(gg.x)) * v0[0]; o[1] = sigmoidf_(bf_hi(gg.x)) * v0[1]; o[2] = sigmoidf_(bf_lo(gg.y)) * v0[2]; o[3] = sigmoidf_(bf_hi(gg.y)) * v0[3];
+                    o[4] = sigmoidf_(bf_lo(gg.z)) * v1[0]; o[5] = sigmoidf_(bf_hi(gg.z)) * v1[1]; o[6] = sigmoidf_(bf_lo(gg.w)) * v1[2]; o[7] = sigmoidf_(bf_hi(gg.w)) * v1[3];
+                    if (ADD) { const u32x4 pp = p[m][bj];
+                        o[0] += bf_lo(pp.x); o[1] += bf_hi(pp.x); o[2] += bf_lo(pp.y); o[3] += bf_hi(pp.y); o[4] += bf_lo(pp.z); o[5] += bf_hi(pp.z); o[6] += bf_lo(pp.w); o[7] += bf_hi(pp.w); }
                     u32x4 w; w.x = cvt_pk_bf16(o[0], o[1]); w.y = cvt_pk_bf16(o[2], o[3]); w.z = cvt_pk_bf16(o[4], o[5]); w.w = cvt_pk_bf16(o[6], o[7]);
-                    *(u32x4*)(rowp + bj * HALF) = w; }
-                asm volatile("" ::: "memory"); }
+                    *(u32x4*)(rowp + bj * HALF) = w; } }
+            asm volatile("" ::: "memory");
+        }
     }
 };
 struct EpiSwiglu {
@@ -123,6 +127,14 @@
     const bf16_t* XC; unsigned* AU; const float* b_a; const float* b_x; const float* sp8; int ldx;
     __device__ __forceinline__ void operator()(const f32x4 (&acc)[2][2][4][2], const Unit& u, int wr, int wc, int fr, int fq) const {
         const int row0 = u.pm * BM + wr * 64 + fr, chb = u.pn * HALF + wc * 32 + 4 * fq;
+        u32x2 xw[2][4][2];
+#pragma unroll
+        for (int ai = 0; ai < 2; ++ai)
+#pragma unroll
+            for (int m = 0; m < 4; ++m)
+#pragma unroll
+                for (int n = 0; n < 2; ++n) xw[ai][m][n] = *(const u32x2*)(XC + (size_t)(row0 + ai * HALF + m * 16) * ldx + chb + 16 * n);
+        asm volatile("" ::: "memory");
 #pragma unroll
         for (int n = 0; n < 2; ++n) { const int ch = chb + 16 * n;
             const f32x4 ba = *(const f32x4*)(b_a + ch), bx = *(const f32x4*)(b_x + ch), sp = *(const f32x4*)(sp8 + ch);
@@ -130,8 +142,8 @@
             for (int ai = 0; ai < 2; ++ai)
 #pragma unroll
                 for (int m = 0; m < 4; ++m) { const size_t row = (size_t)(row0 + ai * HALF + m * 16);
-                    const u32x2 xw = *(const u32x2*)(XC + row * ldx + ch);
-                    const float xv[4] = {bf_lo(xw.x), bf_hi(xw.x), bf_lo(xw.y), bf_hi(xw.y)};
+                    const u32x2 xq = xw[ai][m][n];
+                    const float xv[4] = {bf_lo(xq.x), bf_hi(xq.x), bf_lo(xq.y), bf_hi(xq.y)};
                     const f32x4 rp = acc[ai][0][m][n] + ba, ip = acc[ai][1][m][n] + bx;
                     unsigned w[4];
 #pragma unroll
@@ -142,7 +154,7 @@
                         w[j] = cvt_pk_bf16(la, mult * ig * xv[j]); }
                     u32x4 o; o.x = w[0]; o.y = w[1]; o.z = w[2]; o.w = w[3];
                     *(u32x4*)(AU + row * ldx + ch) = o;
-                    asm volatile("" ::: "memory"); __builtin_amdgcn_sched_barrier(0); } }
+                    __builtin_amdgcn_sched_barrier(0); } }
     }
 };
 
@@ -406,11 +418,7 @@
 }
 __device__ __forceinline__ float dot4(f32x4 a) { return (a.x * a.x + a.y * a.y) + (a.z * a.z + a.w * a.w); }
 
-#ifndef FAKEQ
-#define FAKEQ 0
-#endif
-__device__ __forceinline__ float fq8(float v, float inv, float sc) { float q = __builtin_rintf(v * inv); q = fminf(fmaxf(q, -127.f), 127.f); return q * sc; }
-__device__ __forceinline__ void transpose_item(const float* W, int N, bf16* WT, int ldk, int k0, int n0, int drow0, LAS float* scr, int lane, const unsigned* cmax = nullptr) {
+__device__ __forceinline__ void transpose_item(const float* W, int N, bf16* WT, int ldk, int k0, int n0, int drow0, LAS float* scr, int lane) {
 #pragma unroll 8
     for (int i = 0; i < 32; ++i) { const int kk = 2 * i + (lane >> 5); scr[kk * 33 + (lane & 31)] = W[(size_t)(k0 + kk) * N + n0 + (lane & 31)]; }
     LDS_WAIT(); asm volatile("" ::: "memory");
@@ -418,15 +426,12 @@
 #pragma unroll
     for (int j = 0; j < 4; ++j) { const int n = (lane >> 3) + 8 * j; const LAS float* s = scr + (8 * c) * 33 + n;
         v4u o;
-        if (cmax) { const float am = fmaxf(__uint_as_float(cmax[n0 + n]), 1e-30f), sc = am * (1.0f / 127.0f), inv = 127.0f / am;
-            o.x = cvt_pk_bf16(fq8(s[0 * 33], inv, sc), fq8(s[1 * 33], inv, sc)); o.y = cvt_pk_bf16(fq8(s[2 * 33], inv, sc), fq8(s[3 * 33], inv, sc));
-            o.z = cvt_pk_bf16(fq8(s[4 * 33], inv, sc), fq8(s[5 * 33], inv, sc)); o.w = cvt_pk_bf16(fq8(s[6 * 33], inv, sc), fq8(s[7 * 33], inv, sc)); }
-        else { o.x = cvt_pk_bf16(s[0 * 33], s[1 * 33]); o.y = cvt_pk_bf16(s[2 * 33], s[3 * 33]); o.z = cvt_pk_bf16(s[4 * 33], s[5 * 33]); o.w = cvt_pk_bf16(s[6 * 33], s[7 * 33]); }
+        { o.x = cvt_pk_bf16(s[0 * 33], s[1 * 33]); o.y = cvt_pk_bf16(s[2 * 33], s[3 * 33]); o.z = cvt_pk_bf16(s[4 * 33], s[5 * 33]); o.w = cvt_pk_bf16(s[6 * 33], s[7 * 33]); }
         *(v4u*)(WT + (size_t)(drow0 + n) * ldk + k0 + 8 * c) = o; }
     LDS_WAIT(); asm volatile("" ::: "memory");
 }
 template <int DMAP>
-__device__ __forceinline__ void transpose_matrix(const float* W, int K, int N, bf16* WT, int ldk, int drow_off, LAS float* scr, int lane, int gw, int NGW, int& itbase, const unsigned* cmax = nullptr) {
+__device__ __forceinline__ void transpose_matrix(const float* W, int K, int N, bf16* WT, int ldk, int drow_off, LAS float* scr, int lane, int gw, int NGW, int& itbase) {
     const int nblk = N / 32, nitems = (K / 64) * nblk;
     int it = gw - (itbase % NGW); if (it < 0) it += NGW;
     for (; it < nitems; it += NGW) {
@@ -434,19 +439,11 @@
         int drow;
         if (DMAP == 1) { const int isup = n0 >= DFF ? 1 : 0, j = n0 - isup * DFF; drow = (j >> 7) * 256 + isup * 128 + (j & 127); }
         else drow = n0;
-        transpose_item(W, N, WT, ldk, 64 * kb, n0, drow_off + drow, scr, lane, cmax);
+        transpose_item(W, N, WT, ldk, 64 * kb, n0, drow_off + drow, scr, lane);
     }
     itbase += nitems;
 }
 
-__device__ __forceinline__ void col_amax(const float* W, int K, int N, unsigned* cmax, int gtid, int gthreads) {
-    const int ng = N / 4, nks = K / 256;
-    for (int it = gtid; it < ng * nks; it += gthreads) { const int cgp = it % ng, ks = it / ng;
-        const float* p = W + (size_t)ks * 256 * N + cgp * 4; f32x4 m = {0.f, 0.f, 0.f, 0.f};
-#pragma unroll 8
-        for (int k = 0; k < 256; ++k) { const f32x4 w = *(const f32x4*)(p + (size_t)k * N); m.x = fmaxf(m.x, fabsf(w.x)); m.y = fmaxf(m.y, fabsf(w.y)); m.z = fmaxf(m.z, fabsf(w.z)); m.w = fmaxf(m.w, fabsf(w.w)); }
-        atomicMax(cmax + cgp * 4 + 0, __float_as_uint(m.x)); atomicMax(cmax + cgp * 4 + 1, __float_as_uint(m.y)); atomicMax(cmax + cgp * 4 + 2, __float_as_uint(m.z)); atomicMax(cmax + cgp * 4 + 3, __float_as_uint(m.w)); }
-}
 __device__ __forceinline__ void unpack4(const v2u q, float (&f)[4]) { f[0] = bf_lo(q.x); f[1] = bf_hi(q.x); f[2] = bf_lo(q.y); f[3] = bf_hi(q.y); }
 template <int W>
 __device__ __forceinline__ void conv_pool_chunk(const bf16* PROJ, bf16* XC, bf16* POOLED, const float* conv_w, const float* conv_b, int chunk, int ch0) {
@@ -479,23 +476,29 @@
 #pragma unroll 1
     for (int rb = 0; rb < 4; ++rb) {
 #pragma unroll
-        for (int rr = 0; rr < 16; ++rr) { const int r = rb * 16 + rr;
-            const v2u xn = *(const v2u*)p; const v2u pn = *(const v2u*)(p + 2 * D);
-            float xf[4]; unpack4(xn, xf);
-            float a[4];
-#pragma unroll
-            for (int j = 0; j < 4; ++j) a[j] = cb[j] + cw[0][j] * cx[(rr + 1) & 3][j] + cw[1][j] * cx[(rr + 2) & 3][j] + cw[2][j] * cx[(rr + 3) & 3][j] + cw[3][j] * xf[j];
-#pragma unroll
-            for (int j = 0; j < 4; ++j) cx[rr & 3][j] = xf[j];
-            { v2u o; o.x = cvt_pk_bf16(a[0], a[1]); o.y = cvt_pk_bf16(a[2], a[3]); *(v2u*)xo = o; }
-            float pf[4], of[4]; unpack4(pn, pf); unpack4(ph[rr & (W - 1)], of);
-            ph[rr & (W - 1)] = pn;
-            const int t = t0 + r; const int cnt = (t + 1 < W) ? (t + 1) : W; const float inv = 1.0f / (float)cnt;
-#pragma unroll
-            for (int j = 0; j < 4; ++j) { s[j] += pf[j] - of[j]; a[j] = s[j] * inv - pf[j]; }
-            { v2u o; o.x = cvt_pk_bf16(a[0], a[1]); o.y = cvt_pk_bf16(a[2], a[3]); *(v2u*)po = o; }
-            p += NIN; xo += D; po += D;
-            if ((rr & 7) == 7) asm volatile("" ::: "memory");
+        for (int h8 = 0; h8 < 2; ++h8) {
+            v2u xnb[8], pnb[8];
+#pragma unroll
+            for (int q = 0; q < 8; ++q) { xnb[q] = *(const v2u*)(p + (size_t)q * NIN); pnb[q] = *(const v2u*)(p + (size_t)q * NIN + 2 * D); }
+#pragma unroll
+            for (int q = 0; q < 8; ++q) { const int rr = h8 * 8 + q; const int r = rb * 16 + rr;
+                const v2u xn = xnb[q], pn = pnb[q];
+                float xf[4]; unpack4(xn, xf);
+                float a[4];
+#pragma unroll
+                for (int j = 0; j < 4; ++j) a[j] = cb[j] + cw[0][j] * cx[(rr + 1) & 3][j] + cw[1][j] * cx[(rr + 2) & 3][j] + cw[2][j] * cx[(rr + 3) & 3][j] + cw[3][j] * xf[j];
+#pragma unroll
+                for (int j = 0; j < 4; ++j) cx[rr & 3][j] = xf[j];
+                { v2u o; o.x = cvt_pk_bf16(a[0], a[1]); o.y = cvt_pk_bf16(a[2], a[3]); *(v2u*)(xo + (size_t)q * D) = o; }
+                float pf[4], of[4]; unpack4(pn, pf); unpack4(ph[rr & (W - 1)], of);
+                ph[rr & (W - 1)] = pn;
+                const int t = t0 + r; const int cnt = (t + 1 < W) ? (t + 1) : W; const float inv = 1.0f / (float)cnt;
+#pragma unroll
+                for (int j = 0; j < 4; ++j) { s[j] += pf[j] - of[j]; a[j] = s[j] * inv - pf[j]; }
+                { v2u o; o.x = cvt_pk_bf16(a[0], a[1]); o.y = cvt_pk_bf16(a[2], a[3]); *(v2u*)(po + (size_t)q * D) = o; }
+            }
+            p += 8 * NIN; xo += 8 * D; po += 8 * D;
+            asm volatile("" ::: "memory");
         }
     }
 }
@@ -536,17 +539,14 @@
 #ifndef DUP_MASK
 #define DUP_MASK 0
 
+
 #endif
 #define DUP(k) ((DUP_MASK >> (k)) & 1)
 #define REP(k) _Pragma("unroll 1") for (int rep_ = 0; rep_ < DUP(k) + 1; ++rep_)
 #define BOTH(k) (IN(k) && IN((k) + 1))
     const int gw = vcu * NWAVES + wave, NGW = G * NWAVES;
-    unsigned* cmax_in = (unsigned*)(ws + 512 * 1024); unsigned* cmax_gu = (unsigned*)(ws + 640 * 1024);
 
     if (IN(0)) REP(0) {
-#if FAKEQ
-        col_amax(w_in, D, NIN, cmax_in, bx * NWAVES * 64 + tid, G * NWAVES * 64); col_amax(w_gu, D, NGU, cmax_gu, bx * NWAVES * 64 + tid, G * NWAVES * 64);
-#endif
         {
             LAS float* cact = (LAS float*)lds; LAS float* red = (LAS float*)(lds + 32768);
             for (int i = tid; i < BATCH * D; i += NWAVES * 64) { const float v = cvec[i]; cact[i] = pg8::siluf_(v); }
@@ -573,9 +573,7 @@
         {
             LAS float* scr = (LAS float*)(lds + wave * 16384);
             int itbase = 0;
-#if !FAKEQ
             transpose_matrix<0>(w_in, D, NIN, Win_t, D, 0, scr, lane, gw, NGW, itbase);
-#endif
             for (int h = 0; h < HEADS; ++h) {
                 const int nblk = HD / 32, nitems = (HD / 64) * nblk * 2;
                 int it = gw - (itbase % NGW); if (it < 0) it += NGW;
@@ -593,39 +591,23 @@
     }
 
     if (IN(1)) REP(1) {
-#if FAKEQ
-        { LAS float* scr = (LAS float*)(lds + wave * 16384); int itbase = 0; transpose_matrix<0>(w_in, D, NIN, Win_t, D, 0, scr, lane, gw, NGW, itbase, cmax_in); }
-        __syncthreads();
-#endif
         LAS float* cA = (LAS float*)lds; LAS float* cB = cA + D;
         int cur_b = -1;
-        for (int chunk = vcu; chunk < M / 64; chunk += G) {
-            const int b = chunk / (SEQ / 64);
+        for (int slot = vcu; slot < M / 8; slot += G) {
+            const int b = slot / (SEQ / 8);
             if (b != cur_b) { __syncthreads();
                 for (int i = tid; i < D; i += NWAVES * 64) { cA[i] = g_mix_pre[i] * (1.0f + mod[b * NMOD + 1 * D + i]); cB[i] = mod[b * NMOD + 0 * D + i]; }
                 __syncthreads(); cur_b = b; }
-            for (int r = wave; r < 64; r += NWAVES) { const size_t row = (size_t)chunk * 64 + r;
+            { const size_t row = (size_t)slot * 8 + wave;
                 const f32x4* xr = (const f32x4*)(x + row * D) + lane;
                 f32x4 v[16]; float s = 0.f;
 #pragma unroll
                 for (int j = 0; j < 16; ++j) { v[j] = xr[64 * j]; s += dot4(v[j]); }
                 const float rstd = 1.0f / sqrtf(wave_sum(s) * (1.0f / D) + RMS_EPS);
                 v2u* o8 = (v2u*)(U + row * D) + lane;
-#if FAKEQ
-                float am = 0.f;
-#pragma unroll
-                for (int j = 0; j < 16; ++j) { const f32x4 a = ((const LAS f32x4*)cA)[lane + 64 * j], bb = ((const LAS f32x4*)cB)[lane + 64 * j]; v[j] = v[j] * rstd * a + bb;
-                    am = fmaxf(fmaxf(am, fmaxf(fabsf(v[j].x), fabsf(v[j].y))), fmaxf(fabsf(v[j].z), fabsf(v[j].w))); }
-#pragma unroll
-                for (int o = 1; o < 64; o <<= 1) am = fmaxf(am, __shfl_xor(am, o));
-                am = fmaxf(am, 1e-30f); const float qs = am * (1.0f / 127.0f), qi = 127.0f / am;
-#pragma unroll
-                for (int j = 0; j < 16; ++j) { v2u w; w.x = cvt_pk_bf16(fq8(v[j].x, qi, qs), fq8(v[j].y, qi, qs)); w.y = cvt_pk_bf16(fq8(v[j].z, qi, qs), fq8(v[j].w, qi, qs)); o8[64 * j] = w; }
-#else
 #pragma unroll
                 for (int j = 0; j < 16; ++j) { const f32x4 a = ((const LAS f32x4*)cA)[lane + 64 * j], bb = ((const LAS f32x4*)cB)[lane + 64 * j]; const f32x4 o = v[j] * rstd * a + bb;
                     v2u w; w.x = cvt_pk_bf16(o.x, o.y); w.y = cvt_pk_bf16(o.z, o.w); o8[64 * j] = w; }
-#endif
             }
         }
         if (BOTH(1)) GRID_BAR();
@@ -636,11 +618,6 @@
         pg8::EpiPlain E{PROJ, NIN}; \
         pg8::gemm_phase<pg8::EpiPlain, pg8::StaticOrder, true, true>(lds + RING_OFF, g, S, E); } while (0)
         P2_BODY; if (DUP(2)) { P2_BODY; }
-#ifdef PROBE_FIXED
-        { pg8::Gemm g{U, Win_t, M, NIN, D, D, D, 30}; pg8::FixedOrder S; S.init(M, NIN, G, bx);
-          pg8::EpiPlain E{(bf16*)(ws + WS_AU), NIN};
-          pg8::gemm_phase<pg8::EpiPlain, pg8::FixedOrder, true, true>(lds + RING_OFF, g, S, E); }
-#endif
         if (BOTH(2)) GRID_BAR();
     }
 
@@ -691,12 +668,19 @@
             for (int c = 0; c < chunk; ++c) { const size_t o = ((size_t)(b * SCAN_NC + c)) * D + ch; const f32x4 P = *(const f32x4*)(SCP + o), Hh = *(const f32x4*)(SCH + o); hc = P * hc + Hh; }
             float h[4] = {hc.x, hc.y, hc.z, hc.w};
             const v4u* p = (const v4u*)(AU + row0 * D + ch); const v2u* gp = (const v2u*)(PROJ + row0 * NIN + D + ch); v2u* yo = (v2u*)(YL + row0 * D + ch);
-#pragma unroll 8
-            for (int r = 0; r < SCAN_T; ++r) { const v4u w = p[(size_t)r * (D / 4)]; const v2u gq = gp[(size_t)r * (NIN / 4)]; const unsigned ww[4] = {w.x, w.y, w.z, w.w};
-                const float gg[4] = {bf_lo(gq.x), bf_hi(gq.x), bf_lo(gq.y), bf_hi(gq.y)}; float y[4];
-#pragma unroll
-                for (int j = 0; j < 4; ++j) { const float l = bf_lo(ww[j]), u = bf_hi(ww[j]); h[j] = pg8::fast_exp(l) * h[j] + u; y[j] = h[j] * pg8::gelu_tanh_(gg[j]); }
-                v2u o; o.x = cvt_pk_bf16(y[0], y[1]); o.y = cvt_pk_bf16(y[2], y[3]); yo[(size_t)r * (D / 4)] = o; }
+#pragma unroll 1
+            for (int r0 = 0; r0 < SCAN_T; r0 += 8) {
+                v4u wb[8]; v2u gb[8];
+#pragma unroll
+                for (int q = 0; q < 8; ++q) { wb[q] = p[(size_t)(r0 + q) * (D / 4)]; gb[q] = gp[(size_t)(r0 + q) * (NIN / 4)]; }
+#pragma unroll
+                for (int q = 0; q < 8; ++q) { const v4u w = wb[q]; const v2u gq = gb[q]; const unsigned ww[4] = {w.x, w.y, w.z, w.w};
+                    const float gg[4] = {bf_lo(gq.x), bf_hi(gq.x), bf_lo(gq.y), bf_hi(gq.y)}; float y[4];
+#pragma unroll
+                    for (int j = 0; j < 4; ++j) { const float l = bf_lo(ww[j]), u = bf_hi(ww[j]); h[j] = pg8::fast_exp(l) * h[j] + u; y[j] = h[j] * pg8::gelu_tanh_(gg[j]); }
+                    v2u o; o.x = cvt_pk_bf16(y[0], y[1]); o.y = cvt_pk_bf16(y[2], y[3]); yo[(size_t)(r0 + q) * (D / 4)] = o; }
+                asm volatile("" ::: "memory");
+            }
         }
         if (BOTH(6)) GRID_BAR();
     }
@@ -725,12 +709,12 @@
         {
             LAS float* cG = (LAS float*)lds; LAS float* cA = cG + D; LAS float* cB = cA + D;
             int cur_b = -1;
-            for (int chunk = vcu; chunk < M / 64; chunk += G) {
-                const int b = chunk / (SEQ / 64);
+            for (int slot = vcu; slot < M / 8; slot += G) {
+                const int b = slot / (SEQ / 8);
                 if (b != cur_b) { __syncthreads();
                     for (int i = tid; i < D; i += NWAVES * 64) { cG[i] = mod[b * NMOD + 2 * D + i] * g_mix_post[i]; cA[i] = g_ffn_pre[i] * (1.0f + mod[b * NMOD + 4 * D + i]); cB[i] = mod[b * NMOD + 3 * D + i]; }
                     __syncthreads(); cur_b = b; }
-                for (int r = wave; r < 64; r += NWAVES) { const size_t row = (size_t)chunk * 64 + r;
+                { const size_t row = (size_t)slot * 8 + wave;
                     const f32x4* xr = (const f32x4*)(x + row * D) + lane; const v2u* yr = (const v2u*)(Y + row * D) + lane;
                     f32x4 v[16]; v2u yv[16]; float sy = 0.f;
 #pragma unroll
@@ -744,21 +728,9 @@
                         v[j] = v[j] + gq * (y * rstdy); s1 += dot4(v[j]); v2u w; w.x = cvt_pk_bf16(v[j].x, v[j].y); w.y = cvt_pk_bf16(v[j].z, v[j].w); orow[64 * j] = w; }
                     const float rstd1 = 1.0f / sqrtf(wave_sum(s1) * (1.0f / D) + RMS_EPS);
                     v2u* o8 = (v2u*)(U + row * D) + lane;
-#if FAKEQ
-                    float am = 0.f;
-#pragma unroll
-                    for (int j = 0; j < 16; ++j) { const f32x4 a = ((const LAS f32x4*)cA)[lane + 64 * j], bb = ((const LAS f32x4*)cB)[lane + 64 * j]; v[j] = v[j] * rstd1 * a + bb;
-                        am = fmaxf(fmaxf(am, fmaxf(fabsf(v[j].x), fabsf(v[j].y))), fmaxf(fabsf(v[j].z), fabsf(v[j].w))); }
-#pragma unroll
-                    for (int o = 1; o < 64; o <<= 1) am = fmaxf(am, __shfl_xor(am, o));
-                    am = fmaxf(am, 1e-30f); const float qs = am * (1.0f / 127.0f), qi = 127.0f / am;
-#pragma unroll
-                    for (int j = 0; j < 16; ++j) { v2u w; w.x = cvt_pk_bf16(fq8(v[j].x, qi, qs), fq8(v[j].y, qi, qs)); w.y = cvt_pk_bf16(fq8(v[j].z, qi, qs), fq8(v[j].w, qi, qs)); o8[64 * j] = w; }
-#else
 #pragma unroll
                     for (int j = 0; j < 16; ++j) { const f32x4 a = ((const LAS f32x4*)cA)[lane + 64 * j], bb = ((const LAS f32x4*)cB)[lane + 64 * j]; const f32x4 o = v[j] * rstd1 * a + bb;
                         v2u w; w.x = cvt_pk_bf16(o.x, o.y); w.y = cvt_pk_bf16(o.z, o.w); o8[64 * j] = w; }
-#endif
                 }
             }
         }
@@ -766,12 +738,8 @@
         {
             LAS float* scr = (LAS float*)(lds + wave * 16384);
             int itbase = 0;
-#if FAKEQ
-            transpose_matrix<1>(w_gu, D, NGU, Wgu_t, D, 0, scr, lane, gw, NGW, itbase, cmax_gu);
-#else
             transpose_matrix<1>(w_gu, D, NGU, Wgu_t, D, 0, scr, lane, gw, NGW, itbase);
-#endif
-            transpose_matrix<0>(w_dn, DFF, D, Wdn_t, DFF, 0, scr, lane, gw, NGW, itbase);
+            if (((M / 256) * (NGU / 256)) % G == 0) transpose_matrix<0>(w_dn, DFF, D, Wdn_t, DFF, 0, scr, lane, gw, NGW, itbase);
         }
         if (BOTH(9)) GRID_BAR();
     }
@@ -781,6 +749,9 @@
         pg8::EpiSwiglu E{H, DFF}; \
         pg8::gemm_phase<pg8::EpiSwiglu, pg8::StaticOrder, true, true>(lds + RING_OFF, g, S, E); } while (0)
         P10_BODY; if (DUP(10)) { P10_BODY; }
+        { const int rem10 = ((M / 256) * (NGU / 256)) % G;
+          if (rem10 != 0 && bx >= rem10) { LAS float* scr = (LAS float*)(lds + wave * 16384); int itbase = 0;
+              transpose_matrix<0>(w_dn, DFF, D, Wdn_t, DFF, 0, scr, lane, (bx - rem10) * NWAVES + wave, (G - rem10) * NWAVES, itbase); } }
         if (BOTH(10)) GRID_BAR();
     }
 
@@ -795,12 +766,12 @@
     if (IN(12)) {
         LAS float* cG = (LAS float*)lds;
         int cur_b = -1;
-        for (int chunk = vcu; chunk < M / 64; chunk += G) {
-            const int b = chunk / (SEQ / 64);
+        for (int slot = vcu; slot < M / 8; slot += G) {
+            const int b = slot / (SEQ / 8);
             if (b != cur_b) { __syncthreads();
                 for (int i = tid; i < D; i += NWAVES * 64) cG[i] = mod[b * NMOD + 5 * D + i] * g_ffn_post[i];
                 __syncthreads(); cur_b = b; }
-            for (int r = wave; r < 64; r += NWAVES) { const size_t row = (size_t)chunk * 64 + r;
+            { const size_t row = (size_t)slot * 8 + wave;
                 f32x4* xr = (f32x4*)(out + row * D) + lane; const v2u* yr = (const v2u*)(Y2 + row * D) + lane; const v2u* x1r = (const v2u*)(X1B + row * D) + lane;
                 f32x4 v[16]; v2u yv[16]; float sy = 0.f;
 #pragma unroll
```

New measurement: 7.960 ms. About the same (-1.3%).
